# Kernel optimization log

Measured on AMD Instinct MI355X. Metric: run time of the kernel, lower is better.

Reference implementation:

```python
"""Hybrid parallel-mixer decoder trunk (DEPTH layers) with gated branch merge.

Each layer: h = RMSNorm(x); one combined input projection of h whose columns are
partitioned among three token mixers run in parallel on h:
  A) forgetting attention (FoX), 8 heads x 64, cumulative log-forget-gate logit bias, no rotary;
  B) native sparse attention (NSA), 8 query heads / 2 KV groups x 64, compressed + top-k selected
     (gathered) + sliding-window branches, each with its own K/V, mixed by per-head sigmoid gates;
  C) differential attention, 4 heads (two 64-d softmax maps each, 128-d values), learned lambda.
Every branch output is multiplied by a SiLU gate path (Mamba-style widening), projected to
D_MODEL, merged by per-channel sigmoid gates computed from h, then one output projection and a
residual add. Then the per-layer embedding p[i] is projected to D_MODEL, gated by
sigmoid(W x) and added. A final RMSNorm closes the trunk.

Inputs: x (BATCH, SEQ, D_MODEL) f32, p (DEPTH, BATCH, SEQ, 256) f32, positions (BATCH, SEQ) int32,
plus per-layer parameters stacked on a leading DEPTH axis. Output: (BATCH, SEQ, D_MODEL).
"""
import math
import jax, jax.numpy as jnp
from jax import lax
import numpy as np

D_MODEL = 1024
BATCH = 4
SEQ = 4096
DEPTH = 2

PLE_DIM = 256
HEAD_DIM = 64
ROPE_THETA = 10000.0
Q_BLOCK = 128
NEG = -1e30
BIG = 1e30
EPS = 1e-6
H_A = 8
W_A = H_A * HEAD_DIM
FORGET_BIAS_MEAN = 4.0
H_B = 8
G_B = 2
W_B = H_B * HEAD_DIM
KV_B = G_B * HEAD_DIM
L_CMP = 32
CMP_STRIDE = 16
CMP_HIDDEN = 256
L_SEL = 64
TOP_N = 16
SEL_Q_BLOCK = 64
WINDOW = 512
H_C = 4
DH_C = HEAD_DIM
W_C = H_C * 2 * DH_C
N_BRANCH = 3
SPLIT_SIZES = (W_A, W_A, W_A, H_A, W_A,
               W_B, KV_B, KV_B, KV_B, KV_B, KV_B, KV_B, 3 * H_B, W_B,
               2 * H_C * DH_C, 2 * H_C * DH_C, W_C, W_C,
               N_BRANCH * D_MODEL)
N_IN = sum(SPLIT_SIZES)


def rmsnorm(x, g):
    xf = x.astype(jnp.float32)
    y = xf * lax.rsqrt(jnp.mean(xf * xf, axis=-1, keepdims=True) + EPS)
    return (y * g.astype(jnp.float32)).astype(x.dtype)


def rope(t, positions):
    half = t.shape[-1] // 2
    inv_freq = ROPE_THETA ** (-jnp.arange(half, dtype=jnp.float32) / half)
    ang = positions.astype(jnp.float32)[:, :, None, None] * inv_freq
    cos, sin = jnp.cos(ang), jnp.sin(ang)
    tf = t.astype(jnp.float32)
    t1, t2 = tf[..., :half], tf[..., half:]
    return jnp.concatenate([t1 * cos - t2 * sin, t2 * cos + t1 * sin], axis=-1).astype(t.dtype)


def split_cols(proj):
    points = np.cumsum(np.array(SPLIT_SIZES))[:-1].tolist()
    return jnp.split(proj, points, axis=-1)


def forgetting_attention(q, k, v, logf):
    B, S, H, Dh = q.shape
    nb = S // Q_BLOCK
    scale = Dh ** -0.5
    c = jnp.cumsum(logf, axis=1)
    c_keys = c.transpose(0, 2, 1)
    q_blocks = q.reshape(B, nb, Q_BLOCK, H, Dh).transpose(1, 0, 2, 3, 4)
    c_blocks = c.reshape(B, nb, Q_BLOCK, H).transpose(1, 0, 3, 2)
    kpos = jnp.arange(S)

    def block(args):
        n, qi, ci = args
        s = jnp.einsum('bqhd,bkhd->bhqk', qi, k, preferred_element_type=jnp.float32) * scale
        s = s + ci[..., None] - c_keys[:, :, None, :]
        qpos = n * Q_BLOCK + jnp.arange(Q_BLOCK)
        mask = kpos[None, :] <= qpos[:, None]
        prob = jax.nn.softmax(jnp.where(mask, s, NEG), axis=-1)
        return jnp.einsum('bhqk,bkhd->bqhd', prob.astype(v.dtype), v)

    out = lax.map(block, (jnp.arange(nb), q_blocks, c_blocks))
    return out.transpose(1, 0, 2, 3, 4).reshape(B, S, H, Dh)


def compress_blocks(t, pe, w1, b1, w2):
    B, S, G, Dh = t.shape
    n_c = (S - L_CMP) // CMP_STRIDE + 1
    idx = jnp.arange(n_c)[:, None] * CMP_STRIDE + jnp.arange(L_CMP)[None, :]
    blocks = t[:, idx] + pe[None, None, :, None, :]
    flat = blocks.transpose(0, 1, 3, 2, 4).reshape(B, n_c, G, L_CMP * Dh)
    hid = jax.nn.silu(flat @ w1 + b1)
    return hid @ w2


def nsa_attention(q, q_rot, k_cmp, v_cmp, k_sel, v_sel, k_win, v_win, gates):
    B, S, H, Dh = q.shape
    G = k_sel.shape[2]
    hpg = H // G
    scale = Dh ** -0.5
    n_c = k_cmp.shape[1]
    n_sel = S // L_SEL
    top_n = min(TOP_N, n_sel)
    t = jnp.arange(S)

    qg = q.reshape(B, S, G, hpg, Dh)
    s_c = jnp.einsum('bsghd,bcgd->bghsc', qg, k_cmp, preferred_element_type=jnp.float32) * scale
    c_end = jnp.arange(n_c) * CMP_STRIDE + L_CMP - 1
    mask_c = c_end[None, :] <= t[:, None]
    p_c = jax.nn.softmax(jnp.where(mask_c, s_c, NEG), axis=-1) * mask_c
    o_cmp = jnp.einsum('bghsc,bcgd->bsghd', p_c.astype(v_cmp.dtype), v_cmp).reshape(B, S, H, Dh)

    c_start = jnp.arange(n_c) * CMP_STRIDE
    j_start = jnp.arange(n_sel) * L_SEL
    cover = ((c_start[:, None] < j_start[None, :] + L_SEL)
             & (c_start[:, None] + L_CMP > j_start[None, :])).astype(jnp.float32)
    imp = jnp.einsum('bghsc,cj->bgsj', p_c, cover)
    jj = jnp.arange(n_sel)[None, :]
    tb = (t // L_SEL)[:, None]
    valid = jj <= tb
    forced = (jj == 0) | (jj == tb) | (jj == tb - 1)
    score = jnp.where(forced, BIG, jnp.where(valid, imp, -BIG))
    _, sel_idx = lax.top_k(score, top_n)

    ks_blk = k_sel.reshape(B, n_sel, L_SEL, G, Dh).transpose(0, 3, 1, 2, 4)
    vs_blk = v_sel.reshape(B, n_sel, L_SEL, G, Dh).transpose(0, 3, 1, 2, 4)
    nqb = S // SEL_Q_BLOCK
    q_sb = q_rot.reshape(B, nqb, SEL_Q_BLOCK, G, hpg, Dh).transpose(1, 0, 3, 2, 4, 5)
    idx_sb = sel_idx.reshape(B, G, nqb, SEL_Q_BLOCK, top_n).transpose(2, 0, 1, 3, 4)
    bi = jnp.arange(B)[:, None, None, None]
    gi = jnp.arange(G)[None, :, None, None]

    def sel_block(args):
        n, qi, ii = args
        kg = ks_blk[bi, gi, ii]
        vg = vs_blk[bi, gi, ii]
        s = jnp.einsum('bgqhd,bgqnld->bghqnl', qi, kg, preferred_element_type=jnp.float32) * scale
        kpos = ii[..., None] * L_SEL + jnp.arange(L_SEL)
        qpos = n * SEL_Q_BLOCK + jnp.arange(SEL_Q_BLOCK)
        mask = kpos <= qpos[None, None, :, None, None]
        s = jnp.where(mask[:, :, None], s, NEG).reshape(B, G, hpg, SEL_Q_BLOCK, top_n * L_SEL)
        prob = jax.nn.softmax(s, axis=-1).reshape(B, G, hpg, SEL_Q_BLOCK, top_n, L_SEL)
        return jnp.einsum('bghqnl,bgqnld->bqghd', prob.astype(vg.dtype), vg)

    o_sel = lax.map(sel_block, (jnp.arange(nqb), q_sb, idx_sb))
    o_sel = o_sel.transpose(1, 0, 2, 3, 4, 5).reshape(B, S, H, Dh)

    kw_pad = jnp.pad(k_win, ((0, 0), (WINDOW, 0), (0, 0), (0, 0)))
    vw_pad = jnp.pad(v_win, ((0, 0), (WINDOW, 0), (0, 0), (0, 0)))
    nwb = S // Q_BLOCK
    q_wb = q_rot.reshape(B, nwb, Q_BLOCK, G, hpg, Dh).transpose(1, 0, 2, 3, 4, 5)
    ii_ = jnp.arange(Q_BLOCK)[:, None]
    jw = jnp.arange(Q_BLOCK + WINDOW)[None, :]
    band = (jw > ii_) & (jw <= ii_ + WINDOW)

    def win_block(args):
        n, qi = args
        kk = lax.dynamic_slice_in_dim(kw_pad, n * Q_BLOCK, Q_BLOCK + WINDOW, axis=1)
        vv = lax.dynamic_slice_in_dim(vw_pad, n * Q_BLOCK, Q_BLOCK + WINDOW, axis=1)
        s = jnp.einsum('bqghd,bkgd->bghqk', qi, kk, preferred_element_type=jnp.float32) * scale
        mask = band & (n * Q_BLOCK + jw - WINDOW >= 0)
        prob = jax.nn.softmax(jnp.where(mask, s, NEG), axis=-1)
        return jnp.einsum('bghqk,bkgd->bqghd', prob.astype(vv.dtype), vv)

    o_win = lax.map(win_block, (jnp.arange(nwb), q_wb))
    o_win = o_win.transpose(1, 0, 2, 3, 4, 5).reshape(B, S, H, Dh)

    return gates[..., 0:1] * o_cmp + gates[..., 1:2] * o_sel + gates[..., 2:3] * o_win


def differential_attention(q, k, v, lam, lam_init, subln_g):
    B, S, H, _, Dh = q.shape
    nb = S // Q_BLOCK
    scale = Dh ** -0.5
    q_blocks = q.reshape(B, nb, Q_BLOCK, H, 2, Dh).transpose(1, 0, 2, 3, 4, 5)
    kpos = jnp.arange(S)

    def block(args):
        n, qi = args
        s = jnp.einsum('bqhmd,bkhmd->bhmqk', qi, k, preferred_element_type=jnp.float32) * scale
        qpos = n * Q_BLOCK + jnp.arange(Q_BLOCK)
        mask = kpos[None, :] <= qpos[:, None]
        prob = jax.nn.softmax(jnp.where(mask, s, NEG), axis=-1)
        w = prob[:, :, 0] - lam * prob[:, :, 1]
        return jnp.einsum('bhqk,bkhe->bqhe', w.astype(v.dtype), v)

    out = lax.map(block, (jnp.arange(nb), q_blocks))
    out = out.transpose(1, 0, 2, 3, 4).reshape(B, S, H, 2 * Dh)
    return rmsnorm(out, subln_g) * (1.0 - lam_init)


def setup_inputs(seed: int = 0) -> dict:
    key = jax.random.key(seed)
    ks = jax.random.split(key, 24)
    f32 = jnp.float32

    def nrm(k, shape, scale):
        return jax.random.normal(k, shape, f32) * scale

    x = nrm(ks[0], (BATCH, SEQ, D_MODEL), 1.0)
    p = nrm(ks[1], (DEPTH, BATCH, SEQ, PLE_DIM), 1.0)
    offset = jax.random.randint(ks[2], (BATCH, 1), 0, 1024, dtype=jnp.int32)
    positions = offset + jnp.arange(SEQ, dtype=jnp.int32)[None, :]
    return {
        'x': x,
        'p': p,
        'positions': positions,
        'norm_g': 1.0 + nrm(ks[3], (DEPTH, D_MODEL), 0.02),
        'w_in': nrm(ks[4], (DEPTH, D_MODEL, N_IN), D_MODEL ** -0.5),
        'b_forget': FORGET_BIAS_MEAN + nrm(ks[5], (DEPTH, H_A), 0.5),
        'cmp_pe_k': nrm(ks[6], (DEPTH, L_CMP, HEAD_DIM), 0.1),
        'cmp_w1_k': nrm(ks[7], (DEPTH, L_CMP * HEAD_DIM, CMP_HIDDEN), (L_CMP * HEAD_DIM) ** -0.5),
        'cmp_b1_k': nrm(ks[8], (DEPTH, CMP_HIDDEN), 0.01),
        'cmp_w2_k': nrm(ks[9], (DEPTH, CMP_HIDDEN, HEAD_DIM), CMP_HIDDEN ** -0.5),
        'cmp_pe_v': nrm(ks[10], (DEPTH, L_CMP, HEAD_DIM), 0.1),
        'cmp_w1_v': nrm(ks[11], (DEPTH, L_CMP * HEAD_DIM, CMP_HIDDEN), (L_CMP * HEAD_DIM) ** -0.5),
        'cmp_b1_v': nrm(ks[12], (DEPTH, CMP_HIDDEN), 0.01),
        'cmp_w2_v': nrm(ks[13], (DEPTH, CMP_HIDDEN, HEAD_DIM), CMP_HIDDEN ** -0.5),
        'diff_lam': nrm(ks[14], (DEPTH, 4, DH_C), 0.1),
        'diff_subln_g': 1.0 + nrm(ks[15], (DEPTH, 2 * DH_C), 0.02),
        'w_br_a': nrm(ks[16], (DEPTH, W_A, D_MODEL), W_A ** -0.5),
        'w_br_b': nrm(ks[17], (DEPTH, W_B, D_MODEL), W_B ** -0.5),
        'w_br_c': nrm(ks[18], (DEPTH, W_C, D_MODEL), W_C ** -0.5),
        'w_out': nrm(ks[19], (DEPTH, D_MODEL, D_MODEL), D_MODEL ** -0.5),
        'w_ple': nrm(ks[20], (DEPTH, PLE_DIM, D_MODEL), PLE_DIM ** -0.5),
        'w_ple_gate': nrm(ks[21], (DEPTH, D_MODEL, D_MODEL), D_MODEL ** -0.5),
        'final_g': 1.0 + nrm(ks[22], (D_MODEL,), 0.02),
    }


def reference(x, p, positions, norm_g, w_in, b_forget, cmp_pe_k, cmp_w1_k, cmp_b1_k, cmp_w2_k,
              cmp_pe_v, cmp_w1_v, cmp_b1_v, cmp_w2_v, diff_lam, diff_subln_g,
              w_br_a, w_br_b, w_br_c, w_out, w_ple, w_ple_gate, final_g):
    B, S, D = x.shape
    for i in range(DEPTH):
        h = rmsnorm(x, norm_g[i])
        proj = jnp.einsum('bsd,dn->bsn', h, w_in[i])
        (qa, ka, va, fa, za,
         qb, kcb, vcb, ksb, vsb, kwb, vwb, gb, zb,
         qc, kc, vc, zc, mg) = split_cols(proj)

        logf = jax.nn.log_sigmoid(fa.astype(jnp.float32) + b_forget[i].astype(jnp.float32))
        ya = forgetting_attention(qa.reshape(B, S, H_A, HEAD_DIM), ka.reshape(B, S, H_A, HEAD_DIM),
                                  va.reshape(B, S, H_A, HEAD_DIM), logf)
        ya = ya.reshape(B, S, W_A) * jax.nn.silu(za)

        qb = qb.reshape(B, S, H_B, HEAD_DIM)
        qb_rot = rope(qb, positions)
        k_cmp = compress_blocks(kcb.reshape(B, S, G_B, HEAD_DIM), cmp_pe_k[i], cmp_w1_k[i], cmp_b1_k[i], cmp_w2_k[i])
        v_cmp = compress_blocks(vcb.reshape(B, S, G_B, HEAD_DIM), cmp_pe_v[i], cmp_w1_v[i], cmp_b1_v[i], cmp_w2_v[i])
        k_sel = rope(ksb.reshape(B, S, G_B, HEAD_DIM), positions)
        k_win = rope(kwb.reshape(B, S, G_B, HEAD_DIM), positions)
        gates = jax.nn.sigmoid(gb.reshape(B, S, H_B, 3))
        yb = nsa_attention(qb, qb_rot, k_cmp, v_cmp, k_sel, vsb.reshape(B, S, G_B, HEAD_DIM),
                           k_win, vwb.reshape(B, S, G_B, HEAD_DIM), gates)
        yb = yb.reshape(B, S, W_B) * jax.nn.silu(zb)

        qc = rope(qc.reshape(B, S, 2 * H_C, DH_C), positions).reshape(B, S, H_C, 2, DH_C)
        kc = rope(kc.reshape(B, S, 2 * H_C, DH_C), positions).reshape(B, S, H_C, 2, DH_C)
        lam_init = 0.8 - 0.6 * math.exp(-0.3 * i)
        lq1, lk1, lq2, lk2 = diff_lam[i].astype(jnp.float32)
        lam = jnp.exp(jnp.sum(lq1 * lk1)) - jnp.exp(jnp.sum(lq2 * lk2)) + lam_init
        yc = differential_attention(qc, kc, vc.reshape(B, S, H_C, 2 * DH_C), lam, lam_init, diff_subln_g[i])
        yc = yc.reshape(B, S, W_C) * jax.nn.silu(zc)

        g = jax.nn.sigmoid(mg).reshape(B, S, N_BRANCH, D)
        merged = (g[:, :, 0] * (ya @ w_br_a[i]) + g[:, :, 1] * (yb @ w_br_b[i])
                  + g[:, :, 2] * (yc @ w_br_c[i]))
        x = x + merged @ w_out[i]

        x = x + jax.nn.sigmoid(x @ w_ple_gate[i]) * (p[i] @ w_ple[i])
    return rmsnorm(x, final_g)
```

## Files before the change

### kernel.hip

```cpp
#include <hip/hip_runtime.h>
#include <hip/hip_cooperative_groups.h>
#include <cstdio>
#include <cstdint>

typedef unsigned short bf16;
typedef short bf16x8 __attribute__((ext_vector_type(8)));
typedef float f32x4 __attribute__((ext_vector_type(4)));
typedef float f32x16 __attribute__((ext_vector_type(16)));
typedef unsigned u32x4 __attribute__((ext_vector_type(4)));
typedef unsigned u32x2 __attribute__((ext_vector_type(2)));

constexpr int BATCH = 4, SEQ = 4096, DM = 1024, M = BATCH * SEQ, DEPTH = 2, NIN = 8992, NP = 6144;
constexpr float EPS = 1e-6f;
constexpr float LOG2E = 1.4426950408889634f;
constexpr float C2 = 0.125f * LOG2E;
constexpr size_t MiB = 1u << 20;
constexpr size_t OFF_CTL = 0;
constexpr size_t OFF_WIN = 1 * MiB, OFF_WMG = 13 * MiB, OFF_WBR = 19 * MiB, OFF_CW1 = 22 * MiB, OFF_CW2 = 24 * MiB, OFF_CB1 = 24 * MiB + 128 * 1024;
constexpr size_t OFF_WOUT = 25 * MiB, OFF_WPG = 29 * MiB, OFF_WPL = 33 * MiB;
constexpr size_t OFF_XB = 34 * MiB, OFF_ZA = 66 * MiB, OFF_ZB = 82 * MiB, OFF_ZC = 98 * MiB;
constexpr size_t OFF_COS = 114 * MiB, OFF_SIN = 116 * MiB, OFF_PB = 118 * MiB;
constexpr size_t OFF_LOGF = 134 * MiB, OFF_CF = 134 * MiB + 512 * 1024, OFF_GATES = 135 * MiB, OFF_SSP = 136 * MiB + 512 * 1024;
constexpr size_t OFF_KCMP = 136 * MiB + 768 * 1024, OFF_VCMP = 137 * MiB, OFF_SELM = 137 * MiB + 256 * 1024;
constexpr size_t OFF_QA = 139 * MiB, OFF_KA = 155 * MiB, OFF_VA = 171 * MiB, OFF_QB = 187 * MiB, OFF_QC = 203 * MiB, OFF_KC = 219 * MiB, OFF_VC = 235 * MiB;
constexpr size_t OFF_KCB = 251 * MiB, OFF_VCB = 255 * MiB, OFF_KSEL = 259 * MiB, OFF_KWIN = 263 * MiB, OFF_VSEL = 267 * MiB, OFF_VWIN = 271 * MiB;
constexpr size_t WS_NEED = 275 * MiB;
constexpr size_t OFF_G = 139 * MiB, OFF_MERGED = 171 * MiB, OFF_T = 203 * MiB, OFF_X1B = 203 * MiB, OFF_U = 139 * MiB;
constexpr int CTL_LAM = 64;

__device__ __forceinline__ bf16 f2bf(float f) { unsigned u = __float_as_uint(f); return (bf16)((u + 0x7fffu + ((u >> 16) & 1u)) >> 16); }
__device__ __forceinline__ float bf2f(bf16 h) { return __uint_as_float(((unsigned)h) << 16); }
__device__ __forceinline__ unsigned pk2(float lo, float hi) { return (unsigned)f2bf(lo) | ((unsigned)f2bf(hi) << 16); }
__device__ __forceinline__ float sigmoidf_(float x) { return 1.f / (1.f + __expf(-x)); }
__device__ __forceinline__ float siluf_(float x) { return x / (1.f + __expf(-x)); }
__device__ __forceinline__ float logsigmoidf_(float x) { return x >= 0.f ? -log1pf(expf(-x)) : x - log1pf(expf(x)); }

__device__ __forceinline__ int ktile_off(int s, int d) { return (s >> 6) * 4096 + (d >> 3) * 512 + (s & 63) * 8 + (d & 7); }
__device__ __forceinline__ int vtile_off(int s, int d) { return (s >> 6) * 4096 + (d >> 5) * 2048 + ((s & 63) >> 4) * 512 + (s & 15) * 32 + (d & 31); }
__device__ __forceinline__ int v128_off(int s, int d) { return (s >> 6) * 8192 + (d >> 5) * 2048 + ((s & 63) >> 4) * 512 + (s & 15) * 32 + (d & 31); }

template <int W> __device__ __forceinline__ void store_bf(bf16* dst, const float* v) {
    if constexpr (W == 4) { u32x2 o; o.x = pk2(v[0], v[1]); o.y = pk2(v[2], v[3]); *(u32x2*)dst = o; }
    else { u32x4 o; o.x = pk2(v[0], v[1]); o.y = pk2(v[2], v[3]); o.z = pk2(v[4], v[5]); o.w = pk2(v[6], v[7]); *(u32x4*)dst = o; }
}

__device__ __forceinline__ int win_srccol(int n) {
    const int seg = n >> 6, j = n & 63; const int il = ((j & 1) << 5) + (j >> 1);
    if (seg < 8) return 0 + n;
    if (seg < 16) return 512 + (n - 512);
    if (seg < 24) return 1024 + (n - 1024);
    if (seg < 32) return 1544 + (n - 1536);
    if (seg < 40) return 2056 + (seg - 32) * 64 + il;
    if (seg < 42) return 2568 + (n - 2560);
    if (seg < 44) return 2696 + (n - 2688);
    if (seg < 46) return 2824 + (seg - 44) * 64 + il;
    if (seg < 48) return 3080 + (seg - 46) * 64 + il;
    if (seg < 50) return 2952 + (n - 3072);
    if (seg < 52) return 3208 + (n - 3200);
    if (seg < 60) return 3360 + (n - 3328);
    if (seg < 68) return 3872 + (seg - 60) * 64 + il;
    if (seg < 76) return 4384 + (seg - 68) * 64 + il;
    if (seg < 84) return 4896 + (n - 4864);
    if (seg < 92) return 5408 + (n - 5376);
    if (seg == 92) { if (j < 8) return 1536 + j; if (j < 32) return 3336 + (j - 8); return -1; }
    return -1;
}

enum { EPI_INPROJ = 0, EPI_GATE = 1, EPI_BR0 = 2, EPI_BR1 = 3, EPI_BR2 = 4, EPI_OUT = 5, EPI_U = 6, EPI_PLE = 7 };
struct EpiCtx { unsigned char* ws; const float* bfg; const float* xin; float* X; int gi; };

__device__ __forceinline__ float row_rstd(const unsigned char* ws, int row) {
    const f32x4 sp = *(const f32x4*)(ws + OFF_SSP + (size_t)row * 16);
    return rsqrtf(((sp[0] + sp[1]) + (sp[2] + sp[3])) * (1.f / 1024.f) + EPS);
}
template <int W> __device__ __forceinline__ void rope_apply(const unsigned char* ws, int row, int d, float* v) {
    const float* cs = (const float*)(ws + OFF_COS) + (size_t)row * 32 + (d >> 1);
    const float* sn = (const float*)(ws + OFF_SIN) + (size_t)row * 32 + (d >> 1);
#pragma unroll
    for (int j = 0; j < W / 2; ++j) { const float c = cs[j], s = sn[j], x1 = v[2 * j], x2 = v[2 * j + 1]; v[2 * j] = x1 * c - x2 * s; v[2 * j + 1] = x2 * c + x1 * s; }
}

enum { T_QA = 0, T_KA, T_VA, T_ZA, T_QB, T_CB, T_KROPE, T_VSW, T_ZB, T_QC, T_KC, T_VC, T_ZC, T_SPECIAL };
__device__ __forceinline__ int inproj_type(int t) {
    return t < 2 ? T_QA : t < 4 ? T_KA : t < 6 ? T_VA : t < 8 ? T_ZA : t < 10 ? T_QB : t == 10 ? T_CB : t == 11 ? T_KROPE : t == 12 ? T_VSW : t < 15 ? T_ZB : t < 17 ? T_QC : t < 19 ? T_KC : t < 21 ? T_VC : t < 23 ? T_ZC : T_SPECIAL;
}
struct Pre { float rs; float a[8]; float b[8]; };
template <int KIND, int T> __device__ __forceinline__ void pre_load(const EpiCtx& E, int row, int col, Pre& p) {
    unsigned char* ws = E.ws; const size_t idx = (size_t)row * 1024 + col;
    if constexpr (KIND == EPI_INPROJ) {
        p.rs = row_rstd(ws, row);
        if constexpr (T == T_KROPE || T == T_QC || T == T_KC) { const int d = col & 63;
            const f32x4 c = *(const f32x4*)((const float*)(ws + OFF_COS) + (size_t)row * 32 + (d >> 1)), s = *(const f32x4*)((const float*)(ws + OFF_SIN) + (size_t)row * 32 + (d >> 1));
#pragma unroll
            for (int i = 0; i < 4; ++i) { p.a[i] = c[i]; p.b[i] = s[i]; } }
    } else if constexpr (KIND == EPI_GATE) { p.rs = row_rstd(ws, row);
    } else if constexpr (KIND == EPI_BR0 || KIND == EPI_BR1 || KIND == EPI_BR2) {
        const u32x4 g = *(const u32x4*)((const bf16*)(ws + OFF_G) + idx);
#pragma unroll
        for (int i = 0; i < 4; ++i) { p.a[2 * i] = __uint_as_float(g[i] << 16); p.a[2 * i + 1] = __uint_as_float(g[i] & 0xffff0000u); }
        if constexpr (KIND != EPI_BR0) { const float* T_ = (const float*)(ws + OFF_T) + idx; const f32x4 t0 = *(const f32x4*)T_, t1 = *(const f32x4*)(T_ + 4);
#pragma unroll
            for (int i = 0; i < 4; ++i) { p.b[i] = t0[i]; p.b[4 + i] = t1[i]; } }
    } else if constexpr (KIND == EPI_OUT) { const f32x4 t0 = *(const f32x4*)(E.xin + idx), t1 = *(const f32x4*)(E.xin + idx + 4);
#pragma unroll
        for (int i = 0; i < 4; ++i) { p.a[i] = t0[i]; p.a[4 + i] = t1[i]; }
    } else if constexpr (KIND == EPI_PLE) { const f32x4 t0 = *(const f32x4*)(E.X + idx), t1 = *(const f32x4*)(E.X + idx + 4); const float* U = (const float*)(ws + OFF_U) + idx; const f32x4 u0 = *(const f32x4*)U, u1 = *(const f32x4*)(U + 4);
#pragma unroll
        for (int i = 0; i < 4; ++i) { p.a[i] = t0[i]; p.a[4 + i] = t1[i]; p.b[i] = u0[i]; p.b[4 + i] = u1[i]; }
    }
}
__device__ __forceinline__ void st_f32x8(float* dst, const float* v) { f32x4 a = {v[0], v[1], v[2], v[3]}, b = {v[4], v[5], v[6], v[7]}; *(f32x4*)dst = a; *(f32x4*)(dst + 4) = b; }
template <int KIND, int T> __device__ __forceinline__ void emit_fin(const EpiCtx& E, int row, int col, const float* a, const Pre& p) {
    constexpr int W = 8;
    unsigned char* ws = E.ws; const size_t idx = (size_t)row * 1024 + col;
    float v[W];
    if constexpr (KIND == EPI_INPROJ) {
        const float rs = p.rs;
#pragma unroll
        for (int i = 0; i < W; ++i) v[i] = a[i] * rs;
        const int b = row >> 12, s = row & 4095;
        if constexpr (T == T_KROPE || T == T_QC || T == T_KC) {
#pragma unroll
            for (int j = 0; j < 4; ++j) { const float c = p.a[j], sn = p.b[j], x1 = v[2 * j], x2 = v[2 * j + 1]; v[2 * j] = x1 * c - x2 * sn; v[2 * j + 1] = x2 * c + x1 * sn; } }
        if constexpr (T == T_QA) { const int cc = col, h = cc >> 6, d = cc & 63;
#pragma unroll
            for (int i = 0; i < W; ++i) v[i] *= C2;
            store_bf<W>((bf16*)(ws + OFF_QA) + ((size_t)(b * 8 + h) * 4096 + s) * 64 + d, v);
        } else if constexpr (T == T_KA) { const int cc = col - 512, h = cc >> 6, d = cc & 63;
            store_bf<W>((bf16*)(ws + OFF_KA) + (size_t)(b * 8 + h) * 262144 + ktile_off(s, d), v);
        } else if constexpr (T == T_VA) { const int cc = col - 1024, h = cc >> 6, d = cc & 63;
            store_bf<W>((bf16*)(ws + OFF_VA) + (size_t)(b * 8 + h) * 262144 + vtile_off(s, d), v);
        } else if constexpr (T == T_ZA || T == T_ZB || T == T_ZC) { const int cc = col - (T == T_ZA ? 1536 : T == T_ZB ? 3328 : 5376);
#pragma unroll
            for (int i = 0; i < W; ++i) v[i] = siluf_(v[i]);
            store_bf<W>((bf16*)(ws + (T == T_ZA ? OFF_ZA : T == T_ZB ? OFF_ZB : OFF_ZC)) + (size_t)row * 512 + cc, v);
        } else if constexpr (T == T_QB) { const int cc = col - 2048, h = cc >> 6, d = cc & 63;
#pragma unroll
            for (int i = 0; i < W; ++i) v[i] *= C2;
            store_bf<W>((bf16*)(ws + OFF_QB) + ((size_t)(b * 8 + h) * 4096 + s) * 64 + d, v);
        } else if constexpr (T == T_CB) { const int cc = col - 2560, g = (cc >> 6) & 1, d = cc & 63;
            store_bf<W>((bf16*)(ws + (cc < 128 ? OFF_KCB : OFF_VCB)) + ((size_t)(b * 2 + g) * 4096 + s) * 64 + d, v);
        } else if constexpr (T == T_KROPE) { const int cc = col - 2816, g = (cc >> 6) & 1, d = cc & 63;
            store_bf<W>((bf16*)(ws + (cc < 128 ? OFF_KSEL : OFF_KWIN)) + (size_t)(b * 2 + g) * 262144 + ktile_off(s, d), v);
        } else if constexpr (T == T_VSW) { const int cc = col - 3072, g = (cc >> 6) & 1, d = cc & 63;
            store_bf<W>((bf16*)(ws + (cc < 128 ? OFF_VSEL : OFF_VWIN)) + (size_t)(b * 2 + g) * 262144 + vtile_off(s, d), v);
        } else if constexpr (T == T_QC) { const int cc = col - 3840, h = cc >> 6, d = cc & 63;
#pragma unroll
            for (int i = 0; i < W; ++i) v[i] *= C2;
            store_bf<W>((bf16*)(ws + OFF_QC) + ((size_t)(b * 8 + h) * 4096 + s) * 64 + d, v);
        } else if constexpr (T == T_KC) { const int cc = col - 4352, h = cc >> 6, d = cc & 63;
            store_bf<W>((bf16*)(ws + OFF_KC) + (size_t)(b * 8 + h) * 262144 + ktile_off(s, d), v);
        } else if constexpr (T == T_VC) { const int cc = col - 4864, hc = cc >> 7, d = cc & 127;
            store_bf<W>((bf16*)(ws + OFF_VC) + (size_t)(b * 4 + hc) * 524288 + v128_off(s, d), v);
        } else { const int cc = col - 5888;
            if (cc < 8) { float* o = (float*)(ws + OFF_LOGF) + (size_t)row * 8 + cc;
#pragma unroll
                for (int i = 0; i < W; ++i) o[i] = logsigmoidf_(v[i] + E.bfg[cc + i]) * LOG2E;
            } else if (cc < 32) { float* o = (float*)(ws + OFF_GATES) + (size_t)row * 24 + (cc - 8);
#pragma unroll
                for (int i = 0; i < W; ++i) o[i] = sigmoidf_(v[i]);
            }
        }
    } else if constexpr (KIND == EPI_GATE) {
#pragma unroll
        for (int i = 0; i < W; ++i) v[i] = sigmoidf_(a[i] * p.rs);
        store_bf<W>((bf16*)(ws + OFF_G) + idx, v);
    } else if constexpr (KIND == EPI_BR0 || KIND == EPI_BR1 || KIND == EPI_BR2) {
#pragma unroll
        for (int i = 0; i < W; ++i) { v[i] = p.a[i] * a[i]; if (KIND != EPI_BR0) v[i] += p.b[i]; }
        if constexpr (KIND == EPI_BR2) store_bf<W>((bf16*)(ws + OFF_MERGED) + idx, v);
        else st_f32x8((float*)(ws + OFF_T) + idx, v);
    } else if constexpr (KIND == EPI_OUT) {
#pragma unroll
        for (int i = 0; i < W; ++i) v[i] = p.a[i] + a[i];
        st_f32x8(E.X + idx, v);
        store_bf<W>((bf16*)(ws + OFF_X1B) + idx, v);
    } else if constexpr (KIND == EPI_U) {
        st_f32x8((float*)(ws + OFF_U) + idx, a);
    } else if constexpr (KIND == EPI_PLE) {
#pragma unroll
        for (int i = 0; i < W; ++i) v[i] = p.a[i] + sigmoidf_(a[i]) * p.b[i];
        st_f32x8(E.X + idx, v);
        store_bf<W>((bf16*)(ws + OFF_XB) + idx, v);
    }
}

template <int MODE> __device__ __forceinline__ void d_convT(bool active, int bx, int by, int vt, float (*tile)[65], const float* src, int ld, int K, bf16* dst, const float* kscale) {
    const int n0 = bx * 64, k0 = by * 64, tx = vt & 63, ty = vt >> 6;
    const int n = n0 + tx;
    int sc;
    if (MODE == 0) sc = n; else if (MODE == 1) sc = win_srccol(n); else sc = (n & ~63) + ((n & 1) << 5) + ((n & 63) >> 1);
    if (active) {
#pragma unroll 4
        for (int i = 0; i < 16; ++i) { const int kk = 4 * i + ty; float v = 0.f; if (sc >= 0) { v = src[(size_t)(k0 + kk) * ld + sc]; if (kscale) v *= kscale[k0 + kk]; } tile[tx][kk] = v; }
    }
    __syncthreads();
    if (active) {
#pragma unroll
        for (int p = 0; p < 2; ++p) { const int it = vt + 256 * p, r = it >> 3, c = it & 7; const float* t = &tile[r][8 * c];
            u32x4 o; o.x = pk2(t[0], t[1]); o.y = pk2(t[2], t[3]); o.z = pk2(t[4], t[5]); o.w = pk2(t[6], t[7]);
            *(u32x4*)(dst + (size_t)(n0 + r) * K + k0 + 8 * c) = o; }
    }
    __syncthreads();
}
__device__ __forceinline__ void d_xprep(int vb, int vt, const float* x, unsigned char* ws) {
    const int row = vb * 4 + (vt >> 6), lane = vt & 63;
    const f32x4* xr = (const f32x4*)(x + (size_t)row * 1024) + lane; float ss = 0.f;
    bf16* o = (bf16*)(ws + OFF_XB) + (size_t)row * 1024;
#pragma unroll
    for (int j = 0; j < 4; ++j) { const f32x4 v = xr[64 * j]; ss += (v[0] * v[0] + v[1] * v[1]) + (v[2] * v[2] + v[3] * v[3]); float t[4] = {v[0], v[1], v[2], v[3]}; store_bf<4>(o + 256 * j + 4 * lane, t); }
#pragma unroll
    for (int of = 1; of < 64; of <<= 1) ss += __shfl_xor(ss, of);
    if (lane == 0) { f32x4 s = {ss, 0.f, 0.f, 0.f}; *(f32x4*)(ws + OFF_SSP + (size_t)row * 16) = s; }
}
__device__ __forceinline__ void d_sumsq(int vb, int vt, const float* x, unsigned char* ws) {
    const int row = vb * 4 + (vt >> 6), lane = vt & 63;
    const f32x4* xr = (const f32x4*)(x + (size_t)row * 1024) + lane; float ss = 0.f;
#pragma unroll
    for (int j = 0; j < 4; ++j) { const f32x4 v = xr[64 * j]; ss += (v[0] * v[0] + v[1] * v[1]) + (v[2] * v[2] + v[3] * v[3]); }
#pragma unroll
    for (int of = 1; of < 64; of <<= 1) ss += __shfl_xor(ss, of);
    if (lane == 0) { f32x4 s = {ss, 0.f, 0.f, 0.f}; *(f32x4*)(ws + OFF_SSP + (size_t)row * 16) = s; }
}
__device__ __forceinline__ void d_rope_table(int vb, int vt, const int* pos, unsigned char* ws) {
    const int idx = vb * 256 + vt, row = idx >> 5, i = idx & 31;
    const float inv = exp2f(-(float)i * (13.287712379549449f / 32.f));
    const float ang = (float)pos[row] * inv;
    float s, c; sincosf(ang, &s, &c);
    ((float*)(ws + OFF_COS))[idx] = c; ((float*)(ws + OFF_SIN))[idx] = s;
}
__device__ __forceinline__ void d_pconv(int vb, int vt, const float* p, unsigned char* ws) {
    const size_t i = ((size_t)vb * 256 + vt) * 4;
    const f32x4 v = *(const f32x4*)(p + i); float t[4] = {v[0], v[1], v[2], v[3]}; store_bf<4>((bf16*)(ws + OFF_PB) + i, t);
}
constexpr size_t OFF_CBPART = OFF_CTL + 65536;
__device__ __forceinline__ void d_cb1_part(int u, int vt, const float* pe_k, const float* w1_k, const float* pe_v, const float* w1_v, unsigned char* ws) {
    const int kv = u >> 4, kc = u & 15, j = vt;
    const float* pe = (kv ? pe_v : pe_k) + 128 * kc; const float* w1 = (kv ? w1_v : w1_k) + (size_t)(128 * kc) * 256 + j;
    float acc = 0.f;
#pragma unroll 16
    for (int k = 0; k < 128; ++k) acc += pe[k] * w1[(size_t)k * 256];
    ((float*)(ws + OFF_CBPART))[(kv * 16 + kc) * 256 + j] = acc;
}
__device__ __forceinline__ void d_cb1_sum(int vt, const float* b1_k, const float* b1_v, unsigned char* ws) {
    const int kv = vt >> 8, j = vt & 255; float acc = (kv ? b1_v : b1_k)[j];
#pragma unroll
    for (int kc = 0; kc < 16; ++kc) acc += ((const float*)(ws + OFF_CBPART))[(kv * 16 + kc) * 256 + j];
    ((float*)(ws + OFF_CB1))[kv * 256 + j] = acc;
}
__device__ __forceinline__ void d_lam(int vt, const float* dl, unsigned char* ws, int l) {
    if (vt == 0) { float s1 = 0.f, s2 = 0.f; for (int i = 0; i < 64; ++i) { s1 += dl[i] * dl[64 + i]; s2 += dl[128 + i] * dl[192 + i]; }
        const float li = 0.8f - 0.6f * expf(-0.3f * (float)l); ((float*)(ws + OFF_CTL))[CTL_LAM + l] = expf(s1) - expf(s2) + li; }
}
__device__ __forceinline__ void d_cumsum(int vb, int vt, unsigned char* ws) {
    const int bh = vb, b = bh >> 3, h = bh & 7, lane = vt;
    const float* lf = (const float*)(ws + OFF_LOGF) + ((size_t)(b * 4096 + 64 * lane)) * 8 + h;
    float s = 0.f;
    for (int i = 0; i < 64; ++i) s += lf[i * 8];
    float incl = s;
#pragma unroll
    for (int of = 1; of < 64; of <<= 1) { const float t = __shfl_up(incl, of); if (lane >= of) incl += t; }
    float run = incl - s;
    float* cf = (float*)(ws + OFF_CF) + (size_t)bh * 4096 + 64 * lane;
    for (int i = 0; i < 64; ++i) { run += lf[i * 8]; cf[i] = run; }
}
__device__ __forceinline__ void d_compress(bool active, int vb, int vt, float* hid, unsigned char* ws) {
    const int c = vb & 255, bg = (vb >> 8) & 7, kv = vb >> 11, j = vt;
    bf16* dstK = (bf16*)(ws + OFF_KCMP) + (size_t)bg * 16384; bf16* dstV = (bf16*)(ws + OFF_VCMP) + (size_t)bg * 16384;
    const bool pad = (c == 255);
    if (active && pad) { if (j < 64) { if (kv == 0) dstK[ktile_off(c, j)] = 0; else dstV[vtile_off(c, j)] = 0; } }
    if (active && !pad) {
        const bf16* src = (const bf16*)(ws + (kv ? OFF_VCB : OFF_KCB)) + ((size_t)bg * 4096 + 16 * c) * 64;
        const bf16* w = (const bf16*)(ws + OFF_CW1) + (size_t)(kv * 256 + j) * 2048;
        float acc = ((const float*)(ws + OFF_CB1))[kv * 256 + j];
        for (int k = 0; k < 2048; k += 8) { const bf16x8 a = *(const bf16x8*)(src + k), bb = *(const bf16x8*)(w + k);
#pragma unroll
            for (int i = 0; i < 8; ++i) acc += bf2f((bf16)a[i]) * bf2f((bf16)bb[i]); }
        hid[j] = bf2f(f2bf(siluf_(acc)));
    }
    __syncthreads();
    if (active && !pad && j < 64) { const bf16* w2 = (const bf16*)(ws + OFF_CW2) + (size_t)(kv * 64 + j) * 256; float o = 0.f;
        for (int k = 0; k < 256; ++k) o += hid[k] * bf2f(w2[k]);
        if (kv == 0) dstK[ktile_off(c, j)] = f2bf(o); else dstV[vtile_off(c, j)] = f2bf(o); }
    __syncthreads();
}
__device__ __forceinline__ void d_fox(int vb, int vt, unsigned char* ws) {
    const int bh = (vb & 31), b = bh >> 3, h = bh & 7, t = (vb >> 5) * 64 + vt, tmax = (vb >> 5) * 64 + 63;
    const bf16* Q = (const bf16*)(ws + OFF_QA) + ((size_t)bh * 4096 + t) * 64;
    const bf16* Kb = (const bf16*)(ws + OFF_KA) + (size_t)bh * 262144; const bf16* Vb = (const bf16*)(ws + OFF_VA) + (size_t)bh * 262144;
    const float* cf = (const float*)(ws + OFF_CF) + (size_t)bh * 4096;
    float q[64], o[64];
#pragma unroll
    for (int d = 0; d < 64; ++d) { q[d] = bf2f(Q[d]); o[d] = 0.f; }
    const float ci = cf[t]; float m = -1e30f, l = 0.f;
    for (int j = 0; j <= tmax; ++j) {
        float s = 0.f;
#pragma unroll
        for (int d = 0; d < 64; ++d) s += q[d] * bf2f(Kb[ktile_off(j, d)]);
        s += ci - cf[j];
        if (j <= t) { const float mn = fmaxf(m, s), al = exp2f(m - mn), p = exp2f(s - mn); l = l * al + p; m = mn;
#pragma unroll
            for (int d = 0; d < 64; ++d) o[d] = o[d] * al + p * bf2f(Vb[vtile_off(j, d)]); }
    }
    const float il = 1.f / l; bf16* Y = (bf16*)(ws + OFF_ZA) + (size_t)(b * 4096 + t) * 512 + h * 64;
#pragma unroll
    for (int d = 0; d < 64; ++d) Y[d] = f2bf(o[d] * il * bf2f(Y[d]));
}
__device__ __forceinline__ void d_diff(int vb, int vt, float (*res)[129], unsigned char* ws, const float* subg, int l) {
    const int bhc = (vb & 15), b = bhc >> 2, hc = bhc & 3, t = (vb >> 4) * 64 + vt, tmax = (vb >> 4) * 64 + 63;
    const float lam = ((const float*)(ws + OFF_CTL))[CTL_LAM + l], lam_init = 0.8f - 0.6f * expf(-0.3f * (float)l);
    const bf16* Vb = (const bf16*)(ws + OFF_VC) + (size_t)bhc * 524288;
    for (int dh = 0; dh < 2; ++dh) {
        for (int mp = 0; mp < 2; ++mp) {
            const int hh = b * 8 + hc * 2 + mp;
            const bf16* Q = (const bf16*)(ws + OFF_QC) + ((size_t)hh * 4096 + t) * 64; const bf16* Kb = (const bf16*)(ws + OFF_KC) + (size_t)hh * 262144;
            float q[64], o[64];
#pragma unroll
            for (int d = 0; d < 64; ++d) { q[d] = bf2f(Q[d]); o[d] = 0.f; }
            float m = -1e30f, ls = 0.f;
            for (int j = 0; j <= tmax; ++j) {
                float s = 0.f;
#pragma unroll
                for (int d = 0; d < 64; ++d) s += q[d] * bf2f(Kb[ktile_off(j, d)]);
                if (j <= t) { const float mn = fmaxf(m, s), al = exp2f(m - mn), p = exp2f(s - mn); ls = ls * al + p; m = mn;
#pragma unroll
                    for (int d = 0; d < 64; ++d) o[d] = o[d] * al + p * bf2f(Vb[v128_off(j, dh * 64 + d)]); }
            }
            const float il = 1.f / ls;
#pragma unroll
            for (int d = 0; d < 64; ++d) { if (mp == 0) res[vt][dh * 64 + d] = o[d] * il; else res[vt][dh * 64 + d] -= lam * o[d] * il; }
        }
    }
    float ss = 0.f;
    for (int d = 0; d < 128; ++d) { const float v = res[vt][d]; ss += v * v; }
    const float rs = rsqrtf(ss * (1.f / 128.f) + EPS) * (1.f - lam_init);
    bf16* Y = (bf16*)(ws + OFF_ZC) + (size_t)(b * 4096 + t) * 512 + hc * 128;
    for (int d = 0; d < 128; ++d) Y[d] = f2bf(res[vt][d] * rs * subg[d] * bf2f(Y[d]));
}
__device__ __forceinline__ void d_nsa_topk(int vb, int vt, float (*imp)[65], unsigned char* ws) {
    const int bg = (vb & 7), b = bg >> 1, g = bg & 1, tb = (vb >> 3), t = tb * 64 + vt;
    for (int j = 0; j < 64; ++j) imp[vt][j] = 0.f;
    const int nv = (t >= 31) ? ((t - 31) >> 4) + 1 : 0, nvmax = ((tb * 64 + 63 - 31) >> 4) + 1;
    const bf16* Kc = (const bf16*)(ws + OFF_KCMP) + (size_t)bg * 16384;
    for (int hq = 0; hq < 4; ++hq) {
        const int h = g * 4 + hq;
        const bf16* Q = (const bf16*)(ws + OFF_QB) + ((size_t)(b * 8 + h) * 4096 + t) * 64;
        float q[64];
#pragma unroll
        for (int d = 0; d < 64; ++d) q[d] = bf2f(Q[d]);
        float m = -1e30f, ls = 0.f;
        for (int c = 0; c < nvmax; ++c) { float s = 0.f;
#pragma unroll
            for (int d = 0; d < 64; ++d) s += q[d] * bf2f(Kc[ktile_off(c, d)]);
            if (c < nv) { const float mn = fmaxf(m, s); ls = ls * exp2f(m - mn) + exp2f(s - mn); m = mn; } }
        const float il = nv > 0 ? 1.f / ls : 0.f;
        for (int c = 0; c < nvmax; ++c) { float s = 0.f;
#pragma unroll
            for (int d = 0; d < 64; ++d) s += q[d] * bf2f(Kc[ktile_off(c, d)]);
            if (c < nv) { const float p = exp2f(s - m) * il; imp[vt][c >> 2] += p; if ((c & 3) == 3 && (c >> 2) + 1 < 64) imp[vt][(c >> 2) + 1] += p; } }
    }
    for (int j = 0; j < 64; ++j) { const bool forced = (j == 0) || (j == tb) || (j == tb - 1), valid = j <= tb; const float v = imp[vt][j];
        imp[vt][j] = forced ? 1e30f : (valid ? v : -1e30f); }
    unsigned long long mask = 0ull;
    for (int j = 0; j < 64; ++j) { const float sj = imp[vt][j]; int rank = 0;
        for (int k = 0; k < 64; ++k) { const float sk = imp[vt][k]; rank += (sk > sj || (sk == sj && k < j)) ? 1 : 0; }
        if (rank < 16) mask |= (1ull << j); }
    ((unsigned long long*)(ws + OFF_SELM))[(size_t)bg * 4096 + t] = mask;
}
__device__ __forceinline__ void d_nsa_attn(int vb, int vt, float (*yl)[65], unsigned char* ws) {
    const int bh = (vb & 31), b = bh >> 3, h = bh & 7, g = h >> 2, bg = b * 2 + g, tb = (vb >> 5), t = tb * 64 + vt, row = b * 4096 + t;
    const bf16* Q = (const bf16*)(ws + OFF_QB) + ((size_t)bh * 4096 + t) * 64;
    float q[64], o[64];
#pragma unroll
    for (int d = 0; d < 64; ++d) { q[d] = bf2f(Q[d]); yl[vt][d] = 0.f; }
    const float* gt = (const float*)(ws + OFF_GATES) + (size_t)row * 24 + h * 3;
    const float g0 = gt[0], g1 = gt[1], g2 = gt[2];
    { const int nv = (t >= 31) ? ((t - 31) >> 4) + 1 : 0, nvmax = ((tb * 64 + 63 - 31) >> 4) + 1;
      const bf16* Kc = (const bf16*)(ws + OFF_KCMP) + (size_t)bg * 16384; const bf16* Vc = (const bf16*)(ws + OFF_VCMP) + (size_t)bg * 16384;
      float m = -1e30f, ls = 0.f;
#pragma unroll
      for (int d = 0; d < 64; ++d) o[d] = 0.f;
      for (int c = 0; c < nvmax; ++c) { float s = 0.f;
#pragma unroll
          for (int d = 0; d < 64; ++d) s += q[d] * bf2f(Kc[ktile_off(c, d)]);
          if (c < nv) { const float mn = fmaxf(m, s), al = exp2f(m - mn), p = exp2f(s - mn); ls = ls * al + p; m = mn;
#pragma unroll
              for (int d = 0; d < 64; ++d) o[d] = o[d] * al + p * bf2f(Vc[vtile_off(c, d)]); } }
      const float il = nv > 0 ? g0 / ls : 0.f;
#pragma unroll
      for (int d = 0; d < 64; ++d) yl[vt][d] += o[d] * il; }
    { const float* cs = (const float*)(ws + OFF_COS) + (size_t)row * 32; const float* sn = (const float*)(ws + OFF_SIN) + (size_t)row * 32;
#pragma unroll
      for (int i = 0; i < 32; ++i) { const float c = cs[i], s = sn[i], x1 = q[2 * i], x2 = q[2 * i + 1]; q[2 * i] = bf2f(f2bf(x1 * c - x2 * s)); q[2 * i + 1] = bf2f(f2bf(x2 * c + x1 * s)); } }
    { const unsigned long long mask = ((const unsigned long long*)(ws + OFF_SELM))[(size_t)bg * 4096 + t];
      const bf16* Kb = (const bf16*)(ws + OFF_KSEL) + (size_t)bg * 262144; const bf16* Vb = (const bf16*)(ws + OFF_VSEL) + (size_t)bg * 262144;
      float m = -1e30f, ls = 0.f;
#pragma unroll
      for (int d = 0; d < 64; ++d) o[d] = 0.f;
      for (int j = 0; j <= tb; ++j) { const bool sel = (mask >> j) & 1ull;
          for (int kk = 0; kk < 64; ++kk) { const int kp = j * 64 + kk; float s = 0.f;
#pragma unroll
              for (int d = 0; d < 64; ++d) s += q[d] * bf2f(Kb[ktile_off(kp, d)]);
              if (sel && kp <= t) { const float mn = fmaxf(m, s), al = exp2f(m - mn), p = exp2f(s - mn); ls = ls * al + p; m = mn;
#pragma unroll
                  for (int d = 0; d < 64; ++d) o[d] = o[d] * al + p * bf2f(Vb[vtile_off(kp, d)]); } } }
      const float il = g1 / ls;
#pragma unroll
      for (int d = 0; d < 64; ++d) yl[vt][d] += o[d] * il; }
    { const bf16* Kb = (const bf16*)(ws + OFF_KWIN) + (size_t)bg * 262144; const bf16* Vb = (const bf16*)(ws + OFF_VWIN) + (size_t)bg * 262144;
      float m = -1e30f, ls = 0.f;
#pragma unroll
      for (int d = 0; d < 64; ++d) o[d] = 0.f;
      const int k_lo = max(0, tb * 64 - 511), k_hi = tb * 64 + 63;
      for (int kp = k_lo; kp <= k_hi; ++kp) { float s = 0.f;
#pragma unroll
          for (int d = 0; d < 64; ++d) s += q[d] * bf2f(Kb[ktile_off(kp, d)]);
          if (kp <= t && kp > t - 512) { const float mn = fmaxf(m, s), al = exp2f(m - mn), p = exp2f(s - mn); ls = ls * al + p; m = mn;
#pragma unroll
              for (int d = 0; d < 64; ++d) o[d] = o[d] * al + p * bf2f(Vb[vtile_off(kp, d)]); } }
      const float il = g2 / ls;
#pragma unroll
      for (int d = 0; d < 64; ++d) yl[vt][d] += o[d] * il; }
    bf16* Y = (bf16*)(ws + OFF_ZB) + (size_t)row * 512 + h * 64;
#pragma unroll
    for (int d = 0; d < 64; ++d) Y[d] = f2bf(yl[vt][d] * bf2f(Y[d]));
}
__device__ __forceinline__ void d_final(int vb, int vt, float* X, const float* g) {
    const int row = vb * 4 + (vt >> 6), lane = vt & 63;
    f32x4* xr = (f32x4*)(X + (size_t)row * 1024) + lane; f32x4 v[4]; float ss = 0.f;
#pragma unroll
    for (int j = 0; j < 4; ++j) { v[j] = xr[64 * j]; ss += (v[j][0] * v[j][0] + v[j][1] * v[j][1]) + (v[j][2] * v[j][2] + v[j][3] * v[j][3]); }
#pragma unroll
    for (int of = 1; of < 64; of <<= 1) ss += __shfl_xor(ss, of);
    const float rs = rsqrtf(ss * (1.f / 1024.f) + EPS);
#pragma unroll
    for (int j = 0; j < 4; ++j) { const f32x4 gg = *((const f32x4*)g + 64 * j + lane); xr[64 * j] = v[j] * rs * gg; }
}


namespace pg8 {
#define PG8_LAS __attribute__((address_space(3)))
typedef unsigned short bf16_t;
typedef short bf16x8 __attribute__((ext_vector_type(8)));
typedef float f32x4 __attribute__((ext_vector_type(4)));
typedef unsigned u32x4 __attribute__((ext_vector_type(4)));
constexpr int BM = 256, BK = 64, HALF = 128, HTB = HALF * BK * 2  , STAGE_BYTES = 8 * HTB, NXCD = 8, WGM = 8;

__host__ __device__ __forceinline__ int lds_byte(int r, int c) { const int st = (r >> 4) * 2 + (c >> 5), rr = r & 15, cc = c & 31, ob = rr * 64 + cc * 2; return st * 1024 + (ob ^ (((ob >> 9) & 1) << 5)); }
__host__ __device__ __forceinline__ void stage_rc(int b, int& R, int& C) { const int st = b / 1024, sb = b % 1024, swz = sb ^ (((sb >> 9) & 1) << 5); R = (st >> 1) * 16 + swz / 64; C = (st & 1) * 32 + (swz % 64) / 2; }
__host__ __device__ __forceinline__ int perm32(int rho) { const int n = rho >> 4, i = rho & 15; return 8 * (i >> 2) + 4 * n + (i & 3); }

struct Unit { int pm, pn; };
struct Gemm { const bf16_t* A; const bf16_t* Bt; int M, N, K; };

struct StaticOrder {
    int nM, nN, nwg, G, c;
    __host__ __device__ void init(int M, int N, int G_, int c_) { nM = M / BM; nN = N / BM; nwg = nM * nN; G = G_; c = c_; }
    __host__ __device__ bool next(int i, Unit& u) const {
        const long L = (long)i * G + c; if (L >= nwg) return false;
        int wgid = (int)L; { const int q = nwg / NXCD, r = nwg % NXCD, xcd = wgid % NXCD, off = wgid / NXCD; wgid = (xcd < r ? xcd * (q + 1) : r * (q + 1) + (xcd - r) * q) + off; }
        const int nig = WGM * nN, gid = wgid / nig, fm = gid * WGM, gsz = (nM - fm) < WGM ? (nM - fm) : WGM;
        u.pm = fm + ((wgid % nig) % gsz); u.pn = (wgid % nig) / gsz; return true;
    }
    __device__ __forceinline__ void a_ready(const Unit&) const {}
    __device__ __forceinline__ void done(const Unit&) const {}
};

__device__ __forceinline__ unsigned cvt_pk_bf16(float lo, float hi) { unsigned r; asm volatile("v_cvt_pk_bf16_f32 %0, %1, %2" : "=v"(r) : "v"(lo), "v"(hi)); return r; }
typedef float f32x2 __attribute__((ext_vector_type(2)));
template <class Epi, class Sched, bool ALIGN_EPI = false, bool SP2 = false>
__device__ __forceinline__ void gemm_phase(PG8_LAS unsigned char* lds, const Gemm g, const Sched& S, const Epi& E) {
    int tid_o = threadIdx.x; asm volatile("" : "+v"(tid_o));
    const int tid = tid_o, wid = __builtin_amdgcn_readfirstlane(tid >> 6), lane = tid & 63, wr = wid >> 2, wc = wid & 3, fr = lane & 15, fq = lane >> 4;
    const int K = g.K, nt = K / BK;
    unsigned voffA[2], voffB[2];
#pragma unroll
    for (int i = 0; i < 2; ++i) { int R, C; stage_rc(tid * 16 + i * 8192, R, C); const int Rb = Epi::PERM ? ((R & ~31) + perm32(R & 31)) : R;
        voffA[i] = (unsigned)(R * K + C) * 2u; voffB[i] = (unsigned)(Rb * K + C) * 2u; }
    const size_t kstep = (size_t)(BK * 2);
    const size_t hstep = (size_t)HALF * K * 2;
    const size_t tstep = 2 * hstep;
    const unsigned ldsw = (unsigned)wid * 1024u;
    const int aoff = lds_byte(wr * 64 + fr, fq * 8), boff = lds_byte(wc * 32 + fr, fq * 8);
#define PG8_SA(b, h) (((b) * 2 + (h)) * HTB)
#define PG8_SB(b, h) ((4 + (b) * 2 + (h)) * HTB)
#define PG8_STAGE(bufoff, gbase, voff) do { _Pragma("unroll") for (int _i = 0; _i < 2; ++_i) \
        __builtin_amdgcn_global_load_lds((const unsigned*)((const char*)(gbase) + (voff)[_i]), (PG8_LAS unsigned*)(lds + (bufoff) + ldsw + _i * 8192), 16, 0, 0); } while (0)
#define PG8_LDA(dst, b, h) do { _Pragma("unroll") for (int m = 0; m < 4; ++m) _Pragma("unroll") for (int k = 0; k < 2; ++k) dst[m][k] = *(const PG8_LAS bf16x8*)(lds + PG8_SA(b, h) + aoff + m * 2048 + k * 1024); } while (0)
#define PG8_LDB(dst, b, h) do { _Pragma("unroll") for (int n = 0; n < 2; ++n) _Pragma("unroll") for (int k = 0; k < 2; ++k) dst[n][k] = *(const PG8_LAS bf16x8*)(lds + PG8_SB(b, h) + boff + n * 2048 + k * 1024); } while (0)
#define PG8_MMA(ai, bj, At, Bt) do { __builtin_amdgcn_s_setprio(1); _Pragma("unroll") for (int m = 0; m < 4; ++m) _Pragma("unroll") for (int n = 0; n < 2; ++n) _Pragma("unroll") for (int k = 0; k < 2; ++k) \
        acc[ai][bj][m][n] = __builtin_amdgcn_mfma_f32_16x16x32_bf16(Bt[n][k], At[m][k], acc[ai][bj][m][n], 0, 0, 0); __builtin_amdgcn_s_setprio(0); } while (0)
#define PG8_WAIT_V(n) asm volatile("s_waitcnt vmcnt(" #n ")" ::: "memory")
#define PG8_WAIT_L(n) asm volatile("s_waitcnt lgkmcnt(" #n ")" ::: "memory")
#define PG8_BAR __builtin_amdgcn_s_barrier()
#define PG8_SCHED __builtin_amdgcn_sched_barrier(0)
    Unit cur, nxt; int ui = 0;
    if (!S.next(0, cur)) return;
    f32x4 acc[2][2][4][2];
#pragma unroll
    for (int a = 0; a < 2; ++a)
#pragma unroll
        for (int b = 0; b < 2; ++b)
#pragma unroll
            for (int m = 0; m < 4; ++m)
#pragma unroll
                for (int n = 0; n < 2; ++n) acc[a][b][m][n] = (f32x4){0.f, 0.f, 0.f, 0.f};
    bf16x8 At[4][2], B0[2][2], B1[2][2];
    const char* cA = (const char*)g.A + (size_t)cur.pm * tstep; const char* cB = (const char*)g.Bt + (size_t)cur.pn * tstep;
    S.a_ready(cur);
    if constexpr (SP2) {
        PG8_STAGE(PG8_SB(0, 0), cB, voffB); PG8_STAGE(PG8_SB(0, 1), cB + hstep, voffB); PG8_STAGE(PG8_SA(0, 0), cA, voffA); PG8_STAGE(PG8_SA(0, 1), cA + hstep, voffA);
        if (wr == 1) PG8_BAR;
        PG8_WAIT_V(2); PG8_BAR;
        PG8_STAGE(PG8_SB(1, 0), cB + kstep, voffB); PG8_STAGE(PG8_SA(1, 0), cA + kstep, voffA); PG8_STAGE(PG8_SB(1, 1), cB + hstep + kstep, voffB);
        PG8_WAIT_V(6); PG8_BAR;
    } else {
        PG8_STAGE(PG8_SB(0, 0), cB, voffB); PG8_STAGE(PG8_SA(0, 0), cA, voffA); PG8_STAGE(PG8_SB(0, 1), cB + hstep, voffB); PG8_STAGE(PG8_SA(0, 1), cA + hstep, voffA);
        if (wr == 1) PG8_BAR;
        PG8_WAIT_V(4); PG8_BAR;
        PG8_STAGE(PG8_SB(1, 0), cB + kstep, voffB); PG8_STAGE(PG8_SA(1, 0), cA + kstep, voffA); PG8_STAGE(PG8_SB(1, 1), cB + hstep + kstep, voffB);
        PG8_WAIT_V(6); PG8_BAR;
    }
    for (;;) {
        const bool has_next = S.next(ui + 1, nxt);
        const char* nA = has_next ? (const char*)g.A + (size_t)nxt.pm * tstep : cA; const char* nB = has_next ? (const char*)g.Bt + (size_t)nxt.pn * tstep : cB;
        for (int t = 0; t < nt; t += 2) {
            const bool last = (t == nt - 2);
            const char* a1 = cA + (size_t)(t + 1) * kstep;
            const char* a2 = last ? nA : cA + (size_t)(t + 2) * kstep; const char* b2 = last ? nB : cB + (size_t)(t + 2) * kstep;
            const char* a3 = a2 + kstep; const char* b3 = b2 + kstep;
            if (last && has_next) S.a_ready(nxt);
            if constexpr (SP2) {
            PG8_LDB(B0, 0, 0); PG8_LDB(B1, 0, 1); PG8_SCHED; PG8_LDA(At, 0, 0); PG8_STAGE(PG8_SA(1, 1), a1 + hstep, voffA);
            PG8_WAIT_V(8); PG8_WAIT_L(0); PG8_BAR; PG8_MMA(0, 0, At, B0); PG8_MMA(0, 1, At, B1); PG8_BAR; PG8_SCHED;
            PG8_LDA(At, 0, 1); PG8_STAGE(PG8_SB(0, 0), b2, voffB); PG8_STAGE(PG8_SB(0, 1), b2 + hstep, voffB); PG8_STAGE(PG8_SA(0, 0), a2, voffA);
            PG8_WAIT_V(8); PG8_WAIT_L(0); PG8_BAR; PG8_MMA(1, 0, At, B0); PG8_MMA(1, 1, At, B1); PG8_BAR; PG8_SCHED;
            PG8_LDB(B0, 1, 0); PG8_LDB(B1, 1, 1); PG8_SCHED; PG8_LDA(At, 1, 0); PG8_STAGE(PG8_SA(0, 1), a2 + hstep, voffA);
            PG8_WAIT_V(8); PG8_WAIT_L(0); PG8_BAR; PG8_MMA(0, 0, At, B0); PG8_MMA(0, 1, At, B1); PG8_BAR; PG8_SCHED;
            PG8_LDA(At, 1, 1); PG8_STAGE(PG8_SB(1, 0), b3, voffB); PG8_STAGE(PG8_SB(1, 1), b3 + hstep, voffB); PG8_STAGE(PG8_SA(1, 0), a3, voffA);
            PG8_WAIT_V(8); PG8_WAIT_L(0); PG8_BAR; PG8_MMA(1, 0, At, B0); PG8_MMA(1, 1, At, B1); PG8_BAR; PG8_SCHED;
            } else {
            PG8_LDB(B0, 0, 0); PG8_SCHED; PG8_LDA(At, 0, 0); PG8_STAGE(PG8_SA(1, 1), a1 + hstep, voffA);
            PG8_WAIT_L(8); PG8_BAR; PG8_WAIT_L(0); PG8_MMA(0, 0, At, B0); PG8_BAR; PG8_SCHED;
            PG8_LDB(B1, 0, 1); PG8_STAGE(PG8_SB(0, 0), b2, voffB);
            PG8_BAR; PG8_WAIT_L(0); PG8_MMA(0, 1, At, B1); PG8_BAR;
            PG8_LDA(At, 0, 1); PG8_STAGE(PG8_SA(0, 0), a2, voffA);
            PG8_BAR; PG8_WAIT_L(0); PG8_MMA(1, 0, At, B0); PG8_BAR; PG8_SCHED;
            PG8_STAGE(PG8_SB(0, 1), b2 + hstep, voffB);
            PG8_WAIT_V(6); PG8_BAR; PG8_MMA(1, 1, At, B1); PG8_BAR;
            PG8_LDB(B0, 1, 0); PG8_SCHED; PG8_LDA(At, 1, 0); PG8_STAGE(PG8_SA(0, 1), a2 + hstep, voffA);
            PG8_WAIT_L(8); PG8_BAR; PG8_WAIT_L(0); PG8_MMA(0, 0, At, B0); PG8_BAR; PG8_SCHED;
            PG8_LDB(B1, 1, 1); PG8_STAGE(PG8_SB(1, 0), b3, voffB);
            PG8_BAR; PG8_WAIT_L(0); PG8_MMA(0, 1, At, B1); PG8_BAR;
            PG8_LDA(At, 1, 1); PG8_STAGE(PG8_SA(1, 0), a3, voffA);
            PG8_BAR; PG8_WAIT_L(0); PG8_MMA(1, 0, At, B0); PG8_BAR; PG8_SCHED;
            PG8_STAGE(PG8_SB(1, 1), b3 + hstep, voffB);
            PG8_WAIT_V(6); PG8_BAR; PG8_MMA(1, 1, At, B1); PG8_BAR;
            }
        }
        if constexpr (ALIGN_EPI) { if (wr == 0) PG8_BAR; }
        if constexpr (!Epi::AFTER_DRAIN) { E(acc, cur, wr, wc, fr, fq); S.done(cur); }
        if (!has_next) break;
#pragma unroll
        for (int a = 0; a < 2; ++a)
#pragma unroll
            for (int b = 0; b < 2; ++b)
#pragma unroll
                for (int m = 0; m < 4; ++m)
#pragma unroll
                    for (int n = 0; n < 2; ++n) acc[a][b][m][n] = (f32x4){0.f, 0.f, 0.f, 0.f};
        cur = nxt; cA = nA; cB = nB; ++ui;
        if constexpr (ALIGN_EPI) { if (wr == 1) PG8_BAR; }
    }
    PG8_WAIT_V(0);
    if constexpr (!ALIGN_EPI) { if (wr == 0) PG8_BAR; }
    PG8_BAR;
    if constexpr (Epi::AFTER_DRAIN) { E.fused(acc, cur, wr, wc, fr, fq, lds, wid, lane); S.done(cur); }
#undef PG8_SA
#undef PG8_SB
#undef PG8_STAGE
#undef PG8_LDA
#undef PG8_LDB
#undef PG8_MMA
#undef PG8_WAIT_V
#undef PG8_WAIT_L
#undef PG8_BAR
#undef PG8_SCHED
}
}

template <int KIND> struct EpiFast {
    static constexpr bool PERM = true, AFTER_DRAIN = false;
    EpiCtx E;
    template <int T, int AI, int MH> __device__ __forceinline__ void grp(const pg8::f32x4 (&acc)[2][2][4][2], int row0, int col0) const {
        Pre p00, p01, p10, p11;
        const int r0 = row0 + AI * 128 + (2 * MH) * 16, r1 = r0 + 16;
        pre_load<KIND, T>(E, r0, col0, p00); pre_load<KIND, T>(E, r0, col0 + 128, p01); pre_load<KIND, T>(E, r1, col0, p10); pre_load<KIND, T>(E, r1, col0 + 128, p11);
        { const pg8::f32x4 v0 = acc[AI][0][2 * MH][0], v1 = acc[AI][0][2 * MH][1]; float v[8] = {v0[0], v0[1], v0[2], v0[3], v1[0], v1[1], v1[2], v1[3]}; emit_fin<KIND, T>(E, r0, col0, v, p00); }
        { const pg8::f32x4 v0 = acc[AI][1][2 * MH][0], v1 = acc[AI][1][2 * MH][1]; float v[8] = {v0[0], v0[1], v0[2], v0[3], v1[0], v1[1], v1[2], v1[3]}; emit_fin<KIND, T>(E, r0, col0 + 128, v, p01); }
        { const pg8::f32x4 v0 = acc[AI][0][2 * MH + 1][0], v1 = acc[AI][0][2 * MH + 1][1]; float v[8] = {v0[0], v0[1], v0[2], v0[3], v1[0], v1[1], v1[2], v1[3]}; emit_fin<KIND, T>(E, r1, col0, v, p10); }
        { const pg8::f32x4 v0 = acc[AI][1][2 * MH + 1][0], v1 = acc[AI][1][2 * MH + 1][1]; float v[8] = {v0[0], v0[1], v0[2], v0[3], v1[0], v1[1], v1[2], v1[3]}; emit_fin<KIND, T>(E, r1, col0 + 128, v, p11); }
        asm volatile("" ::: "memory");
    }
    template <int T> __device__ __forceinline__ void run(const pg8::f32x4 (&acc)[2][2][4][2], int row0, int col0) const {
        grp<T, 0, 0>(acc, row0, col0); grp<T, 0, 1>(acc, row0, col0); grp<T, 1, 0>(acc, row0, col0); grp<T, 1, 1>(acc, row0, col0);
    }
    __device__ __forceinline__ void operator()(const pg8::f32x4 (&acc)[2][2][4][2], const pg8::Unit& u, int wr, int wc, int fr, int fq) const {
        const int row0 = u.pm * 256 + wr * 64 + fr, col0 = u.pn * 256 + wc * 32 + 8 * fq;
        if constexpr (KIND == EPI_INPROJ) {
            switch (inproj_type(u.pn)) {
                case T_QA: run<T_QA>(acc, row0, col0); break;
                case T_KA: run<T_KA>(acc, row0, col0); break;
                case T_VA: run<T_VA>(acc, row0, col0); break;
                case T_ZA: run<T_ZA>(acc, row0, col0); break;
                case T_QB: run<T_QB>(acc, row0, col0); break;
                case T_CB: run<T_CB>(acc, row0, col0); break;
                case T_KROPE: run<T_KROPE>(acc, row0, col0); break;
                case T_VSW: run<T_VSW>(acc, row0, col0); break;
                case T_ZB: run<T_ZB>(acc, row0, col0); break;
                case T_QC: run<T_QC>(acc, row0, col0); break;
                case T_KC: run<T_KC>(acc, row0, col0); break;
                case T_VC: run<T_VC>(acc, row0, col0); break;
                case T_ZC: run<T_ZC>(acc, row0, col0); break;
                default: run<T_SPECIAL>(acc, row0, col0); break;
            }
        } else run<0>(acc, row0, col0);
    }
};
#define FAST_GEMM(KIND, Aptr, Bptr, N_, K_, ALIGN) do { pg8::Gemm g_{(const pg8::bf16_t*)(Aptr), (const pg8::bf16_t*)(Bptr), M, (N_), (K_)}; pg8::StaticOrder S_; S_.init(M, (N_), (int)gridDim.x, (int)blockIdx.x); \
        EpiFast<KIND> Ep_{E}; pg8::gemm_phase<EpiFast<KIND>, pg8::StaticOrder, ALIGN, true>((PG8_LAS unsigned char*)lds, g_, S_, Ep_); } while (0)

#define LAS __attribute__((address_space(3)))
typedef short s16x4 __attribute__((ext_vector_type(4)));
typedef short v4i16_t __attribute__((ext_vector_type(4)));
typedef LAS const char* lds_cptr;
constexpr int A_KRING = 0, A_VRING = 49152, A_CFRING = 98304, A_MISC = 104448;
constexpr int A_SLOT = 16384;
constexpr int A_IMP = A_MISC, A_SELM = A_MISC + 16384, A_UMASK = A_SELM + 512, A_SEQ = A_UMASK + 16, A_WQ = A_SEQ + 80;
__device__ __forceinline__ void glds16(const void* gsrc, unsigned lds_dst) { unsigned keep;
    asm volatile("s_mov_b32 %0, m0\n\ts_mov_b32 m0, %2\n\ts_nop 0\n\tglobal_load_lds_dwordx4 %1, off\n\ts_mov_b32 m0, %0" : "=&s"(keep) : "v"(gsrc), "s"(lds_dst) : "memory"); }
__device__ __forceinline__ void glds4(const void* gsrc, unsigned lds_dst) { unsigned keep;
    asm volatile("s_mov_b32 %0, m0\n\ts_mov_b32 m0, %2\n\ts_nop 0\n\tglobal_load_lds_dword %1, off\n\ts_mov_b32 m0, %0" : "=&s"(keep) : "v"(gsrc), "s"(lds_dst) : "memory"); }
#define A_WAIT_BAR(N) asm volatile("s_waitcnt vmcnt(" #N ") lgkmcnt(0)\n\ts_barrier" ::: "memory")
__device__ __forceinline__ s16x4 vtr(lds_cptr p) { return __builtin_bit_cast(s16x4, __builtin_amdgcn_ds_read_tr16_b64_v4i16((LAS v4i16_t*)p)); }
__device__ __forceinline__ unsigned cvtpk(float lo, float hi) { typedef float f2 __attribute__((ext_vector_type(2))); typedef __bf16 b2 __attribute__((ext_vector_type(2))); f2 v = {lo, hi}; b2 b = __builtin_convertvector(v, b2); return __builtin_bit_cast(unsigned, b); }
__device__ __forceinline__ int crow(int r, int hi) { return (r & 3) + 8 * (r >> 2) + 4 * hi; }

template <int NDB> struct FlashSt { f32x16 o[NDB]; float m, l; };
template <int NDB> __device__ __forceinline__ void flash_init(FlashSt<NDB>& st) {
#pragma unroll
    for (int i = 0; i < NDB; ++i)
#pragma unroll
        for (int r = 0; r < 16; ++r) st.o[i][r] = 0.f;
    st.m = -1e30f; st.l = 0.f;
}
template <int NDB> __device__ __forceinline__ void flash_init3(FlashSt<NDB>& st) { flash_init<NDB>(st); st.m = 0.f; }
__device__ __forceinline__ void qk_tile(f32x16& p0, f32x16& p1, lds_cptr kslot, const bf16x8 (&qf)[4], int r32, int hi) {
    const lds_cptr kb = kslot + hi * 1024 + r32 * 16;
    bf16x8 ka[4], kc[4];
#pragma unroll
    for (int d0 = 0; d0 < 4; ++d0) { ka[d0] = *(const LAS bf16x8*)(kb + d0 * 2048); kc[d0] = *(const LAS bf16x8*)(kb + d0 * 2048 + 512); }
#pragma unroll
    for (int d0 = 0; d0 < 4; ++d0) {
        p0 = __builtin_amdgcn_mfma_f32_32x32x16_bf16(ka[d0], qf[d0], p0, 0, 0, 0);
        p1 = __builtin_amdgcn_mfma_f32_32x32x16_bf16(kc[d0], qf[d0], p1, 0, 0, 0);
    }
}
__device__ __forceinline__ float xhalf_max(float a) {
    auto rr = __builtin_amdgcn_permlane32_swap(__float_as_uint(a), __float_as_uint(a), false, false);
    return fmaxf(__uint_as_float(rr[0]), __uint_as_float(rr[1]));
}
__device__ __forceinline__ float rowmax32(const f32x16& p0, const f32x16& p1) {
    float a = fmaxf(p0[0], p1[0]);
#pragma unroll
    for (int r = 1; r < 16; ++r) a = fmaxf(a, fmaxf(p0[r], p1[r]));
    return xhalf_max(a);
}
template <int NDB> __device__ __forceinline__ void pv_tile(f32x16 (&o)[NDB], lds_cptr vslot_l, const f32x16& p0, const f32x16& p1) {
    bf16x8 pf[4];
    { u32x4 w;
      w.x = cvtpk(p0[0], p0[1]); w.y = cvtpk(p0[2], p0[3]); w.z = cvtpk(p0[4], p0[5]); w.w = cvtpk(p0[6], p0[7]); pf[0] = __builtin_bit_cast(bf16x8, w);
      w.x = cvtpk(p0[8], p0[9]); w.y = cvtpk(p0[10], p0[11]); w.z = cvtpk(p0[12], p0[13]); w.w = cvtpk(p0[14], p0[15]); pf[1] = __builtin_bit_cast(bf16x8, w);
      w.x = cvtpk(p1[0], p1[1]); w.y = cvtpk(p1[2], p1[3]); w.z = cvtpk(p1[4], p1[5]); w.w = cvtpk(p1[6], p1[7]); pf[2] = __builtin_bit_cast(bf16x8, w);
      w.x = cvtpk(p1[8], p1[9]); w.y = cvtpk(p1[10], p1[11]); w.z = cvtpk(p1[12], p1[13]); w.w = cvtpk(p1[14], p1[15]); pf[3] = __builtin_bit_cast(bf16x8, w); }
#pragma unroll
    for (int db = 0; db < NDB; ++db) {
        bf16x8 vf[4];
#pragma unroll
        for (int ks = 0; ks < 4; ++ks) { const s16x4 lo = vtr(vslot_l + db * 4096 + ks * 1024), hh = vtr(vslot_l + db * 4096 + ks * 1024 + 512);
            vf[ks] = (bf16x8){lo[0], lo[1], lo[2], lo[3], hh[0], hh[1], hh[2], hh[3]}; }
#pragma unroll
        for (int ks = 0; ks < 4; ++ks) o[db] = __builtin_amdgcn_mfma_f32_32x32x16_bf16(vf[ks], pf[ks], o[db], 0, 0, 0);
    }
}
template <int NDB> __device__ __forceinline__ void flash_update(FlashSt<NDB>& st, f32x16& p0, f32x16& p1, lds_cptr vslot_l) {
    const float rm = rowmax32(p0, p1);
    const float mn = fmaxf(st.m, rm), alpha = __builtin_amdgcn_exp2f(st.m - mn);
    st.m = mn;
    float ls = 0.f;
#pragma unroll
    for (int r = 0; r < 16; ++r) { p0[r] = __builtin_amdgcn_exp2f(p0[r] - mn); p1[r] = __builtin_amdgcn_exp2f(p1[r] - mn); ls += p0[r] + p1[r]; }
    st.l = st.l * alpha + ls;
#pragma unroll
    for (int db = 0; db < NDB; ++db)
#pragma unroll
        for (int r = 0; r < 16; ++r) st.o[db][r] *= alpha;
    pv_tile<NDB>(st.o, vslot_l, p0, p1);
}
__device__ __forceinline__ int lane_vbase(int lane) { return ((lane >> 4) & 1) * 32 + (lane & 3) * 8 + (4 * (lane >> 5) + ((lane & 15) >> 2)) * 64; }
#define DSR128(dst, addr, off) asm volatile("ds_read_b128 %0, %1 offset:%c2" : "=v"(dst) : "v"(addr), "i"(off) : "memory")
#define DSRTR(dst, addr, off) asm volatile("ds_read_b64_tr_b16 %0, %1 offset:%c2" : "=v"(dst) : "v"(addr), "i"(off) : "memory")
#define LGKM_WAIT0() do { asm volatile("s_waitcnt lgkmcnt(0)" ::: "memory"); __builtin_amdgcn_sched_barrier(0); } while (0)
__device__ __forceinline__ void qk_tile2(f32x16& p0, f32x16& p1, unsigned kaddr, const bf16x8 (&qf)[4]) {
    bf16x8 ka0, ka1, ka2, ka3, kc0, kc1, kc2, kc3;
    DSR128(ka0, kaddr, 0); DSR128(kc0, kaddr, 512); DSR128(ka1, kaddr, 2048); DSR128(kc1, kaddr, 2560);
    DSR128(ka2, kaddr, 4096); DSR128(kc2, kaddr, 4608); DSR128(ka3, kaddr, 6144); DSR128(kc3, kaddr, 6656);
    LGKM_WAIT0();
    p0 = __builtin_amdgcn_mfma_f32_32x32x16_bf16(ka0, qf[0], p0, 0, 0, 0); p1 = __builtin_amdgcn_mfma_f32_32x32x16_bf16(kc0, qf[0], p1, 0, 0, 0);
    p0 = __builtin_amdgcn_mfma_f32_32x32x16_bf16(ka1, qf[1], p0, 0, 0, 0); p1 = __builtin_amdgcn_mfma_f32_32x32x16_bf16(kc1, qf[1], p1, 0, 0, 0);
    p0 = __builtin_amdgcn_mfma_f32_32x32x16_bf16(ka2, qf[2], p0, 0, 0, 0); p1 = __builtin_amdgcn_mfma_f32_32x32x16_bf16(kc2, qf[2], p1, 0, 0, 0);
    p0 = __builtin_amdgcn_mfma_f32_32x32x16_bf16(ka3, qf[3], p0, 0, 0, 0); p1 = __builtin_amdgcn_mfma_f32_32x32x16_bf16(kc3, qf[3], p1, 0, 0, 0);
}
struct VFr { s16x4 lo[8], hi[8]; };
template <int DB0> __device__ __forceinline__ void v_issue(VFr& f, unsigned vaddr) {
    DSRTR(f.lo[0], vaddr, DB0 * 4096 + 0);    DSRTR(f.hi[0], vaddr, DB0 * 4096 + 512);
    DSRTR(f.lo[1], vaddr, DB0 * 4096 + 1024); DSRTR(f.hi[1], vaddr, DB0 * 4096 + 1536);
    DSRTR(f.lo[2], vaddr, DB0 * 4096 + 2048); DSRTR(f.hi[2], vaddr, DB0 * 4096 + 2560);
    DSRTR(f.lo[3], vaddr, DB0 * 4096 + 3072); DSRTR(f.hi[3], vaddr, DB0 * 4096 + 3584);
    DSRTR(f.lo[4], vaddr, DB0 * 4096 + 4096); DSRTR(f.hi[4], vaddr, DB0 * 4096 + 4608);
    DSRTR(f.lo[5], vaddr, DB0 * 4096 + 5120); DSRTR(f.hi[5], vaddr, DB0 * 4096 + 5632);
    DSRTR(f.lo[6], vaddr, DB0 * 4096 + 6144); DSRTR(f.hi[6], vaddr, DB0 * 4096 + 6656);
    DSRTR(f.lo[7], vaddr, DB0 * 4096 + 7168); DSRTR(f.hi[7], vaddr, DB0 * 4096 + 7680);
}
#define VFRAG(f, i) ((bf16x8){(f).lo[i][0], (f).lo[i][1], (f).lo[i][2], (f).lo[i][3], (f).hi[i][0], (f).hi[i][1], (f).hi[i][2], (f).hi[i][3]})
__device__ __forceinline__ void pv2(f32x16& oa, f32x16& ob, const VFr& f, const bf16x8 (&pf)[4]) {
    oa = __builtin_amdgcn_mfma_f32_32x32x16_bf16(VFRAG(f, 0), pf[0], oa, 0, 0, 0); ob = __builtin_amdgcn_mfma_f32_32x32x16_bf16(VFRAG(f, 4), pf[0], ob, 0, 0, 0);
    oa = __builtin_amdgcn_mfma_f32_32x32x16_bf16(VFRAG(f, 1), pf[1], oa, 0, 0, 0); ob = __builtin_amdgcn_mfma_f32_32x32x16_bf16(VFRAG(f, 5), pf[1], ob, 0, 0, 0);
    oa = __builtin_amdgcn_mfma_f32_32x32x16_bf16(VFRAG(f, 2), pf[2], oa, 0, 0, 0); ob = __builtin_amdgcn_mfma_f32_32x32x16_bf16(VFRAG(f, 6), pf[2], ob, 0, 0, 0);
    oa = __builtin_amdgcn_mfma_f32_32x32x16_bf16(VFRAG(f, 3), pf[3], oa, 0, 0, 0); ob = __builtin_amdgcn_mfma_f32_32x32x16_bf16(VFRAG(f, 7), pf[3], ob, 0, 0, 0);
}
__device__ __forceinline__ void pack_p(bf16x8 (&pf)[4], const f32x16& p0, const f32x16& p1) {
    u32x4 w;
    w.x = cvtpk(p0[0], p0[1]); w.y = cvtpk(p0[2], p0[3]); w.z = cvtpk(p0[4], p0[5]); w.w = cvtpk(p0[6], p0[7]); pf[0] = __builtin_bit_cast(bf16x8, w);
    w.x = cvtpk(p0[8], p0[9]); w.y = cvtpk(p0[10], p0[11]); w.z = cvtpk(p0[12], p0[13]); w.w = cvtpk(p0[14], p0[15]); pf[1] = __builtin_bit_cast(bf16x8, w);
    w.x = cvtpk(p1[0], p1[1]); w.y = cvtpk(p1[2], p1[3]); w.z = cvtpk(p1[4], p1[5]); w.w = cvtpk(p1[6], p1[7]); pf[2] = __builtin_bit_cast(bf16x8, w);
    w.x = cvtpk(p1[8], p1[9]); w.y = cvtpk(p1[10], p1[11]); w.z = cvtpk(p1[12], p1[13]); w.w = cvtpk(p1[14], p1[15]); pf[3] = __builtin_bit_cast(bf16x8, w);
}
template <int NDB> __device__ __forceinline__ void flash_update2(FlashSt<NDB>& st, f32x16& p0, f32x16& p1, unsigned vaddr) {
    VFr vf; v_issue<0>(vf, vaddr);
    const float rm = rowmax32(p0, p1);
    const float mn = fmaxf(st.m, rm), alpha = __builtin_amdgcn_exp2f(st.m - mn);
    st.m = mn;
    float ls = 0.f;
#pragma unroll
    for (int r = 0; r < 16; ++r) { p0[r] = __builtin_amdgcn_exp2f(p0[r] - mn); p1[r] = __builtin_amdgcn_exp2f(p1[r] - mn); ls += p0[r] + p1[r]; }
    st.l = st.l * alpha + ls;
#pragma unroll
    for (int db = 0; db < NDB; ++db)
#pragma unroll
        for (int r = 0; r < 16; ++r) st.o[db][r] *= alpha;
    bf16x8 pf[4]; pack_p(pf, p0, p1);
    LGKM_WAIT0();
    pv2(st.o[0], st.o[1], vf, pf);
    if constexpr (NDB == 4) { v_issue<2>(vf, vaddr); LGKM_WAIT0(); pv2(st.o[2], st.o[3], vf, pf); }
}
__device__ __forceinline__ float max3_(float a, float b, float c) { float r; asm("v_max3_f32 %0, %1, %2, %3" : "=v"(r) : "v"(a), "v"(b), "v"(c)); return r; }
__device__ __forceinline__ float rowmax32_asm(const f32x16& p0, const f32x16& p1) {
    float a = max3_(p0[0], p0[1], p1[0]), b = max3_(p0[2], p0[3], p1[1]); a = max3_(a, p1[2], p1[3]);
#pragma unroll
    for (int r = 4; r < 16; r += 4) { a = max3_(a, p0[r], p0[r + 1]); b = max3_(b, p0[r + 2], p0[r + 3]); a = max3_(a, p1[r], p1[r + 1]); b = max3_(b, p1[r + 2], p1[r + 3]); }
    float m; asm("v_max_f32_e32 %0, %1, %2" : "=v"(m) : "v"(a), "v"(b));
    auto rr = __builtin_amdgcn_permlane32_swap(__float_as_uint(m), __float_as_uint(m), false, false);
    float o; asm("v_max_f32_e32 %0, %1, %2" : "=v"(o) : "v"(__uint_as_float(rr[0])), "v"(__uint_as_float(rr[1]))); return o;
}
constexpr float FA_THR = 8.f;
template <int NDB> __device__ __forceinline__ bool flash_update3(FlashSt<NDB>& st, f32x16& p0, f32x16& p1, unsigned vaddr) {
    VFr vf; v_issue<0>(vf, vaddr);
    asm volatile("s_nop 15\n\ts_nop 7" : "+v"(p0), "+v"(p1));
    const float rm = rowmax32_asm(p0, p1);
    bool moved = false;
    if (__builtin_expect(__builtin_amdgcn_ballot_w64(rm > FA_THR) != 0ull, 0)) {
        const float dl = fmaxf(rm, 0.f), f = __builtin_amdgcn_exp2f(-dl);
        st.m += dl; st.l *= f;
#pragma unroll
        for (int r = 0; r < 16; ++r) { p0[r] -= dl; p1[r] -= dl; }
#pragma unroll
        for (int db = 0; db < NDB; ++db)
#pragma unroll
            for (int r = 0; r < 16; ++r) st.o[db][r] *= f;
        moved = true;
    }
    float ls = 0.f;
#pragma unroll
    for (int r = 0; r < 16; ++r) { p0[r] = __builtin_amdgcn_exp2f(p0[r]); p1[r] = __builtin_amdgcn_exp2f(p1[r]); ls += p0[r] + p1[r]; }
    st.l += ls;
    bf16x8 pf[4]; pack_p(pf, p0, p1);
    LGKM_WAIT0();
    pv2(st.o[0], st.o[1], vf, pf);
    if constexpr (NDB == 4) { v_issue<2>(vf, vaddr); LGKM_WAIT0(); pv2(st.o[2], st.o[3], vf, pf); }
    return moved;
}
__device__ __forceinline__ void pv_only2(f32x16 (&o)[2], unsigned vaddr, const f32x16& p0, const f32x16& p1) {
    VFr vf; v_issue<0>(vf, vaddr); bf16x8 pf[4]; pack_p(pf, p0, p1); LGKM_WAIT0(); pv2(o[0], o[1], vf, pf);
}

__device__ __forceinline__ void fox_unit(unsigned char* lds, unsigned char* ws, int bh, int qb, int dry = 0) {
    int tid_o = threadIdx.x; asm volatile("" : "+v"(tid_o));
    const int tid = tid_o, lane = tid & 63, wid = __builtin_amdgcn_readfirstlane(tid >> 6), r32 = lane & 31, hi = lane >> 5;
    const unsigned lds0 = (unsigned)(uintptr_t)lds;
    const lds_cptr L = (lds_cptr)lds;
    const int qrow = 256 * qb + 32 * wid + r32, wrow0 = 256 * qb + 32 * wid;
    const int NTl = 4 * (qb + 1);
    const char* Kg = (const char*)(ws + OFF_KA) + (size_t)bh * 524288 + wid * 1024 + lane * 16;
    const char* Vg = (const char*)(ws + OFF_VA) + (size_t)bh * 524288 + wid * 1024 + lane * 16;
    const char* Cg = (const char*)(ws + OFF_CF) + (size_t)bh * 16384 + lane * 4;
    const unsigned kdst = (unsigned)__builtin_amdgcn_readfirstlane(lds0 + A_KRING + wid * 1024), vdst = (unsigned)__builtin_amdgcn_readfirstlane(lds0 + A_VRING + wid * 1024),
                   cdst = (unsigned)__builtin_amdgcn_readfirstlane(lds0 + A_CFRING + wid * 256);
#define FOX_DMA(t, slot) do { glds16(Kg + (size_t)(t) * 8192, kdst + (slot) * A_SLOT); glds16(Vg + (size_t)(t) * 8192, vdst + (slot) * A_SLOT); glds4(Cg + (size_t)(t) * 256, cdst + (slot) * 2048); } while (0)
    asm volatile("s_waitcnt vmcnt(0)" ::: "memory");
    FOX_DMA(0, 0); FOX_DMA(1, 1);
    bf16x8 qf[4];
    { const bf16* Q = (const bf16*)(ws + OFF_QA) + ((size_t)bh * 4096 + qrow) * 64 + 8 * hi;
#pragma unroll
      for (int d0 = 0; d0 < 4; ++d0) qf[d0] = *(const bf16x8*)(Q + 16 * d0); }
    FlashSt<2> st; flash_init3<2>(st);
    const int vb = lane_vbase(lane);
    const unsigned kaddr0 = lds0 + A_KRING + hi * 1024 + r32 * 16, vaddr0 = lds0 + A_VRING + vb;
    asm volatile("" : "+v"(qf[0]), "+v"(qf[1]), "+v"(qf[2]), "+v"(qf[3]));
    asm volatile("s_waitcnt vmcnt(0)" ::: "memory");
    asm volatile("s_barrier" ::: "memory");
    int slot = 0;
    for (int t = 0; t < NTl; ++t) {
        const int s2 = (slot >= 1) ? slot - 1 : 2;
        if (t + 2 < NTl) FOX_DMA(t + 2, s2);
        if (64 * t <= wrow0 + 31 && dry != 4) {
            f32x16 p0, p1;
            { const unsigned ca = lds0 + A_CFRING + slot * 2048 + wid * 256 + 16 * hi; f32x4 c0, c1, c2, c3, c4, c5, c6, c7;
              DSR128(c0, ca, 0); DSR128(c1, ca, 32); DSR128(c2, ca, 64); DSR128(c3, ca, 96); DSR128(c4, ca, 128); DSR128(c5, ca, 160); DSR128(c6, ca, 192); DSR128(c7, ca, 224);
              LGKM_WAIT0();
              p0 = __builtin_shufflevector(__builtin_shufflevector(c0, c1, 0, 1, 2, 3, 4, 5, 6, 7), __builtin_shufflevector(c2, c3, 0, 1, 2, 3, 4, 5, 6, 7), 0, 1, 2, 3, 4, 5, 6, 7, 8, 9, 10, 11, 12, 13, 14, 15);
              p1 = __builtin_shufflevector(__builtin_shufflevector(c4, c5, 0, 1, 2, 3, 4, 5, 6, 7), __builtin_shufflevector(c6, c7, 0, 1, 2, 3, 4, 5, 6, 7), 0, 1, 2, 3, 4, 5, 6, 7, 8, 9, 10, 11, 12, 13, 14, 15);
              p0 = p0 - st.m; p1 = p1 - st.m; }
            qk_tile2(p0, p1, kaddr0 + slot * A_SLOT, qf);
            if (64 * t + 63 > wrow0) {
                const int kb = 64 * t + 4 * hi;
#pragma unroll
                for (int r = 0; r < 16; ++r) { const int kv = kb + (r & 3) + 8 * (r >> 2); if (kv > qrow) p0[r] = -INFINITY; if (kv + 32 > qrow) p1[r] = -INFINITY; }
            }
            if (dry != 3) (void)flash_update3<2>(st, p0, p1, vaddr0 + slot * A_SLOT); else { st.o[0] += p0; st.o[1] += p1; }
        }
        if (dry == 2) { asm volatile("s_waitcnt lgkmcnt(0)\n\ts_barrier" ::: "memory"); } else if (t + 2 < NTl) { A_WAIT_BAR(3); } else { A_WAIT_BAR(0); }
        slot = (slot == 2) ? 0 : slot + 1;
    }
#undef FOX_DMA
    const float lt = st.l + __shfl_xor(st.l, 32), il = 1.f / lt;
    const int b = bh >> 3, h = bh & 7;
    bf16* Y = (bf16*)(ws + OFF_ZA) + (size_t)(b * 4096 + qrow) * 512 + h * 64;
    bf16* Yd = dry ? (bf16*)(ws + OFF_SELM) + (tid * 64) : Y;
#pragma unroll
    for (int db = 0; db < 2; ++db)
#pragma unroll
        for (int rq = 0; rq < 4; ++rq) { bf16* yp = Y + 32 * db + 8 * rq + 4 * hi; bf16* yo = Yd + 32 * db + 8 * rq + 4 * hi; const u32x2 z = *(const u32x2*)yp;
            const float z0 = __uint_as_float(z.x << 16), z1 = __uint_as_float(z.x & 0xffff0000u), z2 = __uint_as_float(z.y << 16), z3 = __uint_as_float(z.y & 0xffff0000u);
            u32x2 o; o.x = pk2(st.o[db][4 * rq] * il * z0, st.o[db][4 * rq + 1] * il * z1); o.y = pk2(st.o[db][4 * rq + 2] * il * z2, st.o[db][4 * rq + 3] * il * z3);
            *(u32x2*)yo = o; }
}

__device__ __forceinline__ void diff_unit(unsigned char* lds, unsigned char* ws, int bhc, int qb, const float* subg, float lam, float lam_init, bool dry = false) {
    int tid_o = threadIdx.x; asm volatile("" : "+v"(tid_o));
    const int tid = tid_o, lane = tid & 63, wid = __builtin_amdgcn_readfirstlane(tid >> 6), r32 = lane & 31, hi = lane >> 5;
    const int map = wid >> 2, wl = wid & 3;
    const unsigned lds0 = (unsigned)(uintptr_t)lds;
    const lds_cptr L = (lds_cptr)lds;
    const int b = bhc >> 2, hc = bhc & 3;
    const int qrow = 128 * qb + 32 * wl + r32, wrow0 = 128 * qb + 32 * wl;
    const int NTl = 2 * (qb + 1);
    const char* Kg = (const char*)(ws + OFF_KC) + (size_t)(b * 8 + hc * 2) * 524288 + wid * 1024 + lane * 16;
    const char* Vg = (const char*)(ws + OFF_VC) + (size_t)bhc * 1048576 + wid * 1024 + lane * 16;
    const unsigned kdst = (unsigned)__builtin_amdgcn_readfirstlane(lds0 + A_KRING + wid * 1024), vdst = (unsigned)__builtin_amdgcn_readfirstlane(lds0 + A_VRING + wid * 1024);
#define DIFF_DMA(t, slot) do { glds16(Kg + (size_t)(t) * 8192, kdst + (slot) * A_SLOT); glds16(Kg + 524288 + (size_t)(t) * 8192, kdst + (slot) * A_SLOT + 8192); \
        glds16(Vg + (size_t)(t) * 16384, vdst + (slot) * A_SLOT); glds16(Vg + (size_t)(t) * 16384 + 8192, vdst + (slot) * A_SLOT + 8192); } while (0)
    asm volatile("s_waitcnt vmcnt(0)" ::: "memory");
    DIFF_DMA(0, 0); DIFF_DMA(1, 1);
    bf16x8 qf[4];
    { const bf16* Q = (const bf16*)(ws + OFF_QC) + ((size_t)(b * 8 + hc * 2 + map) * 4096 + qrow) * 64 + 8 * hi;
#pragma unroll
      for (int d0 = 0; d0 < 4; ++d0) qf[d0] = *(const bf16x8*)(Q + 16 * d0); }
    FlashSt<4> st; flash_init3<4>(st);
    f32x16 negm;
#pragma unroll
    for (int r = 0; r < 16; ++r) negm[r] = 0.f;
    const int vb = lane_vbase(lane);
    const unsigned kaddr0 = lds0 + A_KRING + map * 8192 + hi * 1024 + r32 * 16, vaddr0 = lds0 + A_VRING + vb;
    asm volatile("" : "+v"(qf[0]), "+v"(qf[1]), "+v"(qf[2]), "+v"(qf[3]));
    asm volatile("s_waitcnt vmcnt(0)" ::: "memory");
    asm volatile("s_barrier" ::: "memory");
    int slot = 0;
    for (int t = 0; t < NTl; ++t) {
        const int s2 = (slot >= 1) ? slot - 1 : 2;
        if (t + 2 < NTl) DIFF_DMA(t + 2, s2);
        if (64 * t <= wrow0 + 31) {
            f32x16 p0 = negm, p1 = negm;
            qk_tile2(p0, p1, kaddr0 + slot * A_SLOT, qf);
            if (64 * t + 63 > wrow0) {
                const int kb = 64 * t + 4 * hi;
#pragma unroll
                for (int r = 0; r < 16; ++r) { const int kv = kb + (r & 3) + 8 * (r >> 2); if (kv > qrow) p0[r] = -INFINITY; if (kv + 32 > qrow) p1[r] = -INFINITY; }
            }
            if (flash_update3<4>(st, p0, p1, vaddr0 + slot * A_SLOT)) {
#pragma unroll
                for (int r = 0; r < 16; ++r) negm[r] = -st.m; }
        }
        if (t + 2 < NTl) { A_WAIT_BAR(4); } else { A_WAIT_BAR(0); }
        slot = (slot == 2) ? 0 : slot + 1;
    }
#undef DIFF_DMA
    const float lt = st.l + __shfl_xor(st.l, 32), il = 1.f / lt;
    LAS float* stage = (LAS float*)lds + wl * 4096 + r32;
    if (map == 1) {
#pragma unroll
        for (int db = 0; db < 4; ++db)
#pragma unroll
            for (int r = 0; r < 16; ++r) stage[(32 * db + crow(r, hi)) * 32] = st.o[db][r] * il;
    }
    asm volatile("s_waitcnt lgkmcnt(0)\n\ts_barrier" ::: "memory");
    if (map == 0) {
        float ss = 0.f;
#pragma unroll
        for (int db = 0; db < 4; ++db)
#pragma unroll
            for (int r = 0; r < 16; ++r) { const float v = st.o[db][r] * il - lam * stage[(32 * db + crow(r, hi)) * 32]; st.o[db][r] = v; ss += v * v; }
        ss += __shfl_xor(ss, 32);
        const float rs = rsqrtf(ss * (1.f / 128.f) + EPS) * (1.f - lam_init);
        bf16* Y = (bf16*)(ws + OFF_ZC) + (size_t)(b * 4096 + qrow) * 512 + hc * 128;
        bf16* Yd = dry ? (bf16*)(ws + OFF_SELM) + (tid * 128) : Y;
#pragma unroll
        for (int db = 0; db < 4; ++db)
#pragma unroll
            for (int rq = 0; rq < 4; ++rq) { const int d = 32 * db + 8 * rq + 4 * hi; bf16* yp = Y + d; bf16* yo = Yd + d; const u32x2 z = *(const u32x2*)yp; const f32x4 g = *(const f32x4*)(subg + d);
                const float z0 = __uint_as_float(z.x << 16), z1 = __uint_as_float(z.x & 0xffff0000u), z2 = __uint_as_float(z.y << 16), z3 = __uint_as_float(z.y & 0xffff0000u);
                u32x2 o; o.x = pk2(st.o[db][4 * rq] * rs * g[0] * z0, st.o[db][4 * rq + 1] * rs * g[1] * z1); o.y = pk2(st.o[db][4 * rq + 2] * rs * g[2] * z2, st.o[db][4 * rq + 3] * rs * g[3] * z3);
                *(u32x2*)yo = o; }
    }
    asm volatile("s_waitcnt lgkmcnt(0)\n\ts_barrier" ::: "memory");
}

constexpr int N_IMP = A_MISC, N_SELM = N_IMP + 64 * 65 * 4, N_UMASK = N_SELM + 512, N_SEQC = N_UMASK + 16, N_SEQD = N_SEQC + 80, N_CNT = N_SEQD + 16;
template <int MODE> __device__ __forceinline__ void nsa_ring(FlashSt<2>& st, unsigned char* lds, const char* Kg, const char* Vg, unsigned kdst, unsigned vdst, int n, int seqoff,
                                                             const bf16x8 (&qf)[4], int tb, int qloc, unsigned selLo, unsigned selHi, int r32, int hi, int vb) {
    const lds_cptr L = (lds_cptr)lds;
    const LAS unsigned char* seq = (const LAS unsigned char*)(L + seqoff);
    const unsigned lds0r = (unsigned)(uintptr_t)lds;
#define NSA_DMA(j, slot) do { glds16(Kg + (size_t)(j) * 8192, kdst + (slot) * A_SLOT); glds16(Vg + (size_t)(j) * 8192, vdst + (slot) * A_SLOT); } while (0)
    asm volatile("s_waitcnt vmcnt(0)" ::: "memory");
    { const int j0 = __builtin_amdgcn_readfirstlane((int)seq[0]); NSA_DMA(j0, 0); if (n > 1) { const int j1 = __builtin_amdgcn_readfirstlane((int)seq[1]); NSA_DMA(j1, 1); } }
    A_WAIT_BAR(0);
    int slot = 0;
    f32x16 negm;
#pragma unroll
    for (int r = 0; r < 16; ++r) negm[r] = 0.f;
    for (int i = 0; i < n; ++i) {
        const int s2 = (slot >= 1) ? slot - 1 : 2;
        if (i + 2 < n) { const int j2 = __builtin_amdgcn_readfirstlane((int)seq[i + 2]); NSA_DMA(j2, s2); }
        const int j = __builtin_amdgcn_readfirstlane((int)seq[i]);
        f32x16 p0 = negm, p1 = negm;
        qk_tile2(p0, p1, lds0r + A_KRING + hi * 1024 + r32 * 16 + slot * A_SLOT, qf);
        if (j == tb) {
#pragma unroll
            for (int r = 0; r < 16; ++r) { const int kv = 4 * hi + (r & 3) + 8 * (r >> 2); if (kv > qloc) p0[r] = -INFINITY; if (kv + 32 > qloc) p1[r] = -INFINITY; }
        } else if (MODE == 0) {
            const bool sel = (((j < 32) ? (selLo >> j) : (selHi >> (j - 32))) & 1u) != 0u;
            if (!sel) {
#pragma unroll
                for (int r = 0; r < 16; ++r) { p0[r] = -INFINITY; p1[r] = -INFINITY; } }
        } else if (j == tb - 8) {
#pragma unroll
            for (int r = 0; r < 16; ++r) { const int kv = 4 * hi + (r & 3) + 8 * (r >> 2); if (kv <= qloc) p0[r] = -INFINITY; if (kv + 32 <= qloc) p1[r] = -INFINITY; }
        }
        if (flash_update3<2>(st, p0, p1, lds0r + A_VRING + vb + slot * A_SLOT)) {
#pragma unroll
            for (int r = 0; r < 16; ++r) negm[r] = -st.m; }
        if (i + 2 < n) { A_WAIT_BAR(2); } else { A_WAIT_BAR(0); }
        slot = (slot == 2) ? 0 : slot + 1;
    }
#undef NSA_DMA
}
__device__ __forceinline__ void nsa_unit(unsigned char* lds, unsigned char* ws, int bg, int tb, bool dry = false) {
    int tid_o = threadIdx.x; asm volatile("" : "+v"(tid_o));
    const int tid = tid_o, lane = tid & 63, wid = __builtin_amdgcn_readfirstlane(tid >> 6), r32 = lane & 31, hi = lane >> 5;
    const unsigned lds0 = (unsigned)(uintptr_t)lds;
    const lds_cptr L = (lds_cptr)lds;
    const int b = bg >> 1, g = bg & 1, h = 4 * g + (wid >> 1), qloc = 32 * (wid & 1) + r32, t = 64 * tb + qloc, row = b * 4096 + t;
    const unsigned kdst = (unsigned)__builtin_amdgcn_readfirstlane(lds0 + A_KRING + wid * 1024), vdst = (unsigned)__builtin_amdgcn_readfirstlane(lds0 + A_VRING + wid * 1024);
    const int vb = lane_vbase(lane);
    LAS float* imp = (LAS float*)(L + N_IMP);
    LAS unsigned* selm = (LAS unsigned*)(L + N_SELM);
    LAS unsigned* umask = (LAS unsigned*)(L + N_UMASK);
    const int nvmax = 4 * tb + 3, nct = (nvmax + 63) >> 6;
    for (int i = tid; i < 64 * 65; i += 512) imp[i] = 0.f;
    if (tid < 128) selm[tid] = 0u;
    if (tid < 2) umask[tid] = 0u;
    asm volatile("s_waitcnt vmcnt(0)" ::: "memory");
    { const char* Kc = (const char*)(ws + OFF_KCMP) + (size_t)bg * 32768 + wid * 1024 + lane * 16; const char* Vc = (const char*)(ws + OFF_VCMP) + (size_t)bg * 32768 + wid * 1024 + lane * 16;
      for (int ct = 0; ct < nct; ++ct) { glds16(Kc + ct * 8192, kdst + ct * 8192); glds16(Vc + ct * 8192, vdst + ct * 8192); } }
    bf16x8 qf[4];
    const bf16* Qp = (const bf16*)(ws + OFF_QB) + ((size_t)(b * 8 + h) * 4096 + t) * 64 + 8 * hi;
#pragma unroll
    for (int d0 = 0; d0 < 4; ++d0) qf[d0] = *(const bf16x8*)(Qp + 16 * d0);
    const float* gt = (const float*)(ws + OFF_GATES) + (size_t)row * 24 + (h & 7) * 3;
    float g0 = gt[0], g1 = gt[1], g2 = gt[2];
    asm volatile("" : "+v"(qf[0]), "+v"(qf[1]), "+v"(qf[2]), "+v"(qf[3]), "+v"(g0), "+v"(g1), "+v"(g2));
    A_WAIT_BAR(0);
    const int nv = (t >= 31) ? ((t - 31) >> 4) + 1 : 0;
    f32x16 y[2];
    {
        float m = -1e30f, l = 0.f;
        for (int ct = 0; ct < nct; ++ct) {
            f32x16 p0, p1;
#pragma unroll
            for (int r = 0; r < 16; ++r) { p0[r] = 0.f; p1[r] = 0.f; }
            qk_tile2(p0, p1, lds0 + A_KRING + hi * 1024 + r32 * 16 + ct * 8192, qf);
            const int cb = 64 * ct + 4 * hi;
#pragma unroll
            for (int r = 0; r < 16; ++r) { const int c = cb + (r & 3) + 8 * (r >> 2); if (c >= nv) p0[r] = -INFINITY; if (c + 32 >= nv) p1[r] = -INFINITY; }
            const float rm = rowmax32(p0, p1), mn = fmaxf(m, rm);
            float ls = 0.f;
#pragma unroll
            for (int r = 0; r < 16; ++r) ls += __builtin_amdgcn_exp2f(p0[r] - mn) + __builtin_amdgcn_exp2f(p1[r] - mn);
            l = l * __builtin_amdgcn_exp2f(m - mn) + ls; m = mn;
        }
        const float lt = l + __shfl_xor(l, 32), il = lt > 0.f ? 1.f / lt : 0.f;
        f32x16 oc[2];
#pragma unroll
        for (int r = 0; r < 16; ++r) { oc[0][r] = 0.f; oc[1][r] = 0.f; }
        for (int ct = 0; ct < nct; ++ct) {
            f32x16 p0, p1;
#pragma unroll
            for (int r = 0; r < 16; ++r) { p0[r] = 0.f; p1[r] = 0.f; }
            qk_tile2(p0, p1, lds0 + A_KRING + hi * 1024 + r32 * 16 + ct * 8192, qf);
            const int cb = 64 * ct + 4 * hi;
#pragma unroll
            for (int r = 0; r < 16; ++r) { const int c = cb + (r & 3) + 8 * (r >> 2);
                p0[r] = (c >= nv) ? 0.f : __builtin_amdgcn_exp2f(p0[r] - m) * il; p1[r] = (c + 32 >= nv) ? 0.f : __builtin_amdgcn_exp2f(p1[r] - m) * il; }
            LAS float* ir = imp + qloc * 65 + 16 * ct + hi;
#pragma unroll
            for (int rq = 0; rq < 4; ++rq) {
                const float q0 = (p0[4 * rq] + p0[4 * rq + 1]) + (p0[4 * rq + 2] + p0[4 * rq + 3]), q1 = (p1[4 * rq] + p1[4 * rq + 1]) + (p1[4 * rq + 2] + p1[4 * rq + 3]);
                __hip_atomic_fetch_add(ir + 2 * rq, q0, __ATOMIC_RELAXED, __HIP_MEMORY_SCOPE_WORKGROUP);
                __hip_atomic_fetch_add(ir + 2 * rq + 1, p0[4 * rq + 3], __ATOMIC_RELAXED, __HIP_MEMORY_SCOPE_WORKGROUP);
                __hip_atomic_fetch_add(ir + 8 + 2 * rq, q1, __ATOMIC_RELAXED, __HIP_MEMORY_SCOPE_WORKGROUP);
                if (16 * ct + 8 + 2 * rq + hi + 1 < 64) __hip_atomic_fetch_add(ir + 8 + 2 * rq + 1, p1[4 * rq + 3], __ATOMIC_RELAXED, __HIP_MEMORY_SCOPE_WORKGROUP);
            }
            pv_only2(oc, lds0 + A_VRING + vb + ct * 8192, p0, p1);
        }
#pragma unroll
        for (int r = 0; r < 16; ++r) { y[0][r] = g0 * oc[0][r]; y[1][r] = g0 * oc[1][r]; }
    }
    asm volatile("s_waitcnt lgkmcnt(0)\n\ts_barrier" ::: "memory");
    {
        const int q = tid >> 3, part = tid & 7;
        float sc[8];
#pragma unroll
        for (int i = 0; i < 8; ++i) { const int j = 8 * part + i; const bool forced = (j == 0) || (j == tb) || (j == tb - 1);
            sc[i] = forced ? 1e30f : (j <= tb ? imp[q * 65 + j] : -1e30f); }
#pragma unroll
        for (int i = 0; i < 8; ++i) imp[q * 65 + 8 * part + i] = sc[i];
        asm volatile("s_waitcnt lgkmcnt(0)\n\ts_barrier" ::: "memory");
        int rank[8];
#pragma unroll
        for (int i = 0; i < 8; ++i) rank[i] = 0;
        for (int k = 0; k < 64; ++k) { const float sk = imp[q * 65 + k];
#pragma unroll
            for (int i = 0; i < 8; ++i) rank[i] += (sk > sc[i] || (sk == sc[i] && k < 8 * part + i)) ? 1 : 0; }
        unsigned bits = 0u;
#pragma unroll
        for (int i = 0; i < 8; ++i) bits |= (rank[i] < 16) ? (1u << i) : 0u;
        bits <<= 8 * (part & 3);
        __hip_atomic_fetch_or(selm + q * 2 + (part >> 2), bits, __ATOMIC_RELAXED, __HIP_MEMORY_SCOPE_WORKGROUP);
        __hip_atomic_fetch_or(umask + (part >> 2), bits, __ATOMIC_RELAXED, __HIP_MEMORY_SCOPE_WORKGROUP);
        asm volatile("s_waitcnt lgkmcnt(0)\n\ts_barrier" ::: "memory");
        if (tid == 0) {
            LAS unsigned char* sq = (LAS unsigned char*)(L + N_SEQC); LAS unsigned char* sd = (LAS unsigned char*)(L + N_SEQD); LAS int* cnt = (LAS int*)(L + N_CNT);
            const unsigned long long um = ((unsigned long long)umask[1] << 32) | umask[0];
            int n = 0; sq[n++] = (unsigned char)tb;
            for (int j = 0; j < tb; ++j) if ((um >> j) & 1ull) sq[n++] = (unsigned char)j;
            cnt[0] = n;
            int n2 = 0; sd[n2++] = (unsigned char)tb;
            for (int j = (tb >= 8 ? tb - 8 : 0); j < tb; ++j) sd[n2++] = (unsigned char)j;
            cnt[1] = n2;
        }
        asm volatile("s_waitcnt lgkmcnt(0)\n\ts_barrier" ::: "memory");
    }
    const unsigned selLo = selm[qloc * 2], selHi = selm[qloc * 2 + 1];
    const int nC = __builtin_amdgcn_readfirstlane(((const LAS int*)(L + N_CNT))[0]), nD = __builtin_amdgcn_readfirstlane(((const LAS int*)(L + N_CNT))[1]);
    { const float* cs = (const float*)(ws + OFF_COS) + (size_t)row * 32 + 4 * hi; const float* sn = (const float*)(ws + OFF_SIN) + (size_t)row * 32 + 4 * hi;
#pragma unroll
      for (int d0 = 0; d0 < 4; ++d0) { const f32x4 c = *(const f32x4*)(cs + 8 * d0), s = *(const f32x4*)(sn + 8 * d0); u32x4 w = __builtin_bit_cast(u32x4, qf[d0]); u32x4 o;
#pragma unroll
          for (int e = 0; e < 4; ++e) { const float x1 = __uint_as_float(w[e] << 16), x2 = __uint_as_float(w[e] & 0xffff0000u); o[e] = pk2(x1 * c[e] - x2 * s[e], x2 * c[e] + x1 * s[e]); }
          qf[d0] = __builtin_bit_cast(bf16x8, o); } }
    asm volatile("" : "+v"(qf[0]), "+v"(qf[1]), "+v"(qf[2]), "+v"(qf[3]));
    {
        FlashSt<2> st; flash_init3<2>(st);
        const char* Kg = (const char*)(ws + OFF_KSEL) + (size_t)bg * 524288 + wid * 1024 + lane * 16; const char* Vg = (const char*)(ws + OFF_VSEL) + (size_t)bg * 524288 + wid * 1024 + lane * 16;
        nsa_ring<0>(st, lds, Kg, Vg, kdst, vdst, nC, N_SEQC, qf, tb, qloc, selLo, selHi, r32, hi, vb);
        const float lt = st.l + __shfl_xor(st.l, 32), sc = g1 / lt;
#pragma unroll
        for (int r = 0; r < 16; ++r) { y[0][r] += sc * st.o[0][r]; y[1][r] += sc * st.o[1][r]; }
    }
    {
        FlashSt<2> st; flash_init3<2>(st);
        const char* Kg = (const char*)(ws + OFF_KWIN) + (size_t)bg * 524288 + wid * 1024 + lane * 16; const char* Vg = (const char*)(ws + OFF_VWIN) + (size_t)bg * 524288 + wid * 1024 + lane * 16;
        nsa_ring<1>(st, lds, Kg, Vg, kdst, vdst, nD, N_SEQD, qf, tb, qloc, selLo, selHi, r32, hi, vb);
        const float lt = st.l + __shfl_xor(st.l, 32), sc = g2 / lt;
#pragma unroll
        for (int r = 0; r < 16; ++r) { y[0][r] += sc * st.o[0][r]; y[1][r] += sc * st.o[1][r]; }
    }
    bf16* Y = (bf16*)(ws + OFF_ZB) + (size_t)row * 512 + h * 64;
    bf16* Yd = dry ? (bf16*)(ws + OFF_SELM) + (tid * 64) : Y;
#pragma unroll
    for (int db = 0; db < 2; ++db)
#pragma unroll
        for (int rq = 0; rq < 4; ++rq) { bf16* yp = Y + 32 * db + 8 * rq + 4 * hi; bf16* yo = Yd + 32 * db + 8 * rq + 4 * hi; const u32x2 z = *(const u32x2*)yp;
            const float z0 = __uint_as_float(z.x << 16), z1 = __uint_as_float(z.x & 0xffff0000u), z2 = __uint_as_float(z.y << 16), z3 = __uint_as_float(z.y & 0xffff0000u);
            u32x2 o; o.x = pk2(y[db][4 * rq] * z0, y[db][4 * rq + 1] * z1); o.y = pk2(y[db][4 * rq + 2] * z2, y[db][4 * rq + 3] * z3);
            *(u32x2*)yo = o; }
}

__device__ __forceinline__ void compress_unit(unsigned char* lds, unsigned char* ws, int kv, int bg, int rc) {
    int tid_o = threadIdx.x; asm volatile("" : "+v"(tid_o));
    const int tid = tid_o, lane = tid & 63, wid = __builtin_amdgcn_readfirstlane(tid >> 6), r32 = lane & 31, hi = lane >> 5;
    const int c = 32 * rc + r32;
    const int cl = c < 255 ? c : 254;
    const bf16* Ap = (const bf16*)(ws + (kv ? OFF_VCB : OFF_KCB)) + ((size_t)bg * 4096 + 16 * cl) * 64 + 8 * hi;
    const bf16* Bp = (const bf16*)(ws + OFF_CW1) + (size_t)(kv * 256 + 32 * wid + r32) * 2048 + 8 * hi;
    f32x16 acc;
#pragma unroll
    for (int r = 0; r < 16; ++r) acc[r] = 0.f;
#pragma unroll 8
    for (int k = 0; k < 2048; k += 16) {
        const bf16x8 a = *(const bf16x8*)(Ap + k), w = *(const bf16x8*)(Bp + k);
        acc = __builtin_amdgcn_mfma_f32_32x32x16_bf16(w, a, acc, 0, 0, 0);
    }
    const float* cb = (const float*)(ws + OFF_CB1) + kv * 256 + 32 * wid + 4 * hi;
    bf16x8 hf[2];
    { float hv[16];
#pragma unroll
      for (int rq = 0; rq < 4; ++rq) { const f32x4 bb = *(const f32x4*)(cb + 8 * rq);
#pragma unroll
          for (int e = 0; e < 4; ++e) hv[4 * rq + e] = siluf_(acc[4 * rq + e] + bb[e]); }
      u32x4 w0, w1;
      w0.x = pk2(hv[0], hv[1]); w0.y = pk2(hv[2], hv[3]); w0.z = pk2(hv[4], hv[5]); w0.w = pk2(hv[6], hv[7]);
      w1.x = pk2(hv[8], hv[9]); w1.y = pk2(hv[10], hv[11]); w1.z = pk2(hv[12], hv[13]); w1.w = pk2(hv[14], hv[15]);
      hf[0] = __builtin_bit_cast(bf16x8, w0); hf[1] = __builtin_bit_cast(bf16x8, w1); }
    const bf16* W2 = (const bf16*)(ws + OFF_CW2) + (size_t)kv * 64 * 256 + 32 * wid + 4 * hi;
    f32x16 po[2];
#pragma unroll
    for (int dbk = 0; dbk < 2; ++dbk) {
#pragma unroll
        for (int r = 0; r < 16; ++r) po[dbk][r] = 0.f;
#pragma unroll
        for (int s = 0; s < 2; ++s) {
            const bf16* wr = W2 + (size_t)(32 * dbk + r32) * 256 + 16 * s;
            const u32x2 lo = *(const u32x2*)wr, hh = *(const u32x2*)(wr + 8);
            u32x4 wv; wv.x = lo.x; wv.y = lo.y; wv.z = hh.x; wv.w = hh.y;
            po[dbk] = __builtin_amdgcn_mfma_f32_32x32x16_bf16(__builtin_bit_cast(bf16x8, wv), hf[s], po[dbk], 0, 0, 0);
        }
    }
    LAS float* part = (LAS float*)lds;
    __syncthreads();
#pragma unroll
    for (int dbk = 0; dbk < 2; ++dbk)
#pragma unroll
        for (int r = 0; r < 16; ++r) part[(wid * 64 + 32 * dbk + crow(r, hi)) * 32 + r32] = po[dbk][r];
    __syncthreads();
    {
        const int row = tid & 31, d4 = tid >> 5, cc = 32 * rc + row;
        float o[4];
#pragma unroll
        for (int e = 0; e < 4; ++e) { float sum = 0.f;
#pragma unroll
            for (int w = 0; w < 8; ++w) sum += part[(w * 64 + 4 * d4 + e) * 32 + row];
            o[e] = (cc < 255) ? sum : 0.f; }
        bf16* dst = (bf16*)(ws + (kv ? OFF_VCMP : OFF_KCMP)) + (size_t)bg * 16384 + (kv ? vtile_off(cc, 4 * d4) : ktile_off(cc, 4 * d4));
        store_bf<4>(dst, o);
    }
    __syncthreads();
}
__device__ __forceinline__ void cumsum_unit(unsigned char* lds, unsigned char* ws, int bh) {
    int tid_o = threadIdx.x; asm volatile("" : "+v"(tid_o));
    const int tid = tid_o, lane = tid & 63, wid = tid >> 6, b = bh >> 3, h = bh & 7;
    const float* lf = (const float*)(ws + OFF_LOGF) + ((size_t)(b * 4096 + 8 * tid)) * 8 + h;
    float v[8]; float s = 0.f;
#pragma unroll
    for (int i = 0; i < 8; ++i) { s += lf[i * 8]; v[i] = s; }
    float incl = s;
#pragma unroll
    for (int of = 1; of < 64; of <<= 1) { const float t = __shfl_up(incl, of); if (lane >= of) incl += t; }
    LAS float* wsum = (LAS float*)lds;
    __syncthreads();
    if (lane == 63) wsum[wid] = incl;
    __syncthreads();
    float base = incl - s;
    for (int w = 0; w < wid; ++w) base += wsum[w];
    float* cf = (float*)(ws + OFF_CF) + (size_t)bh * 4096 + 8 * tid;
    f32x4 o0 = {-(base + v[0]), -(base + v[1]), -(base + v[2]), -(base + v[3])}, o1 = {-(base + v[4]), -(base + v[5]), -(base + v[6]), -(base + v[7])};
    *(f32x4*)cf = o0; *(f32x4*)(cf + 4) = o1;
    __syncthreads();
}

constexpr size_t OFF_BAR = OFF_CTL + 131072;
constexpr int LDS_BARST = 131072 + 64;
#define XB_TMO      128
#define XB_XCNT(j)  (256  + 64 * (j))
#define XB_XSUB(j)  (1280 + 64 * (j))
#define XB_XGEN(j)  (2304 + 64 * (j))
#define XB_TOP      3328
#define XB_TOPGEN   3392
#define XCD_BAR_WORDS 3456
#define XB_SPIN_CAP (1u << 18)

__device__ __forceinline__ unsigned xb_ld(unsigned* p)              { return __hip_atomic_load(p, __ATOMIC_RELAXED, __HIP_MEMORY_SCOPE_AGENT); }
__device__ __forceinline__ unsigned xb_add(unsigned* p, unsigned v) { return __hip_atomic_fetch_add(p, v, __ATOMIC_RELAXED, __HIP_MEMORY_SCOPE_AGENT); }
__device__ __forceinline__ unsigned xb_xcc_id() { return (unsigned)__builtin_amdgcn_s_getreg((3 << 11) | 20) & 0xFu; }
#define XB_SPIN(cond, bar) do { unsigned _sp = 0; while (cond) { __builtin_amdgcn_s_sleep(1); \
    if ((++_sp & 255u) == 0u) { if (xb_ld(&(bar)[XB_TMO])) break; if (_sp > XB_SPIN_CAP) { atomicAdd(&(bar)[XB_TMO], 1u); break; } } } } while (0)

struct XcdBarrier {
    unsigned* bar; unsigned x;
    volatile LAS unsigned* st;
};

__device__ __forceinline__ XcdBarrier xcd_barrier_post(unsigned* bar, volatile LAS unsigned* st) {
    XcdBarrier b; b.bar = bar; b.x = xb_xcc_id(); b.st = st;
    if (threadIdx.x == 0) (void)xb_add(&bar[XB_XCNT(b.x)], 1u);
    return b;
}
__device__ __forceinline__ void xcd_barrier_complete(unsigned* bar, unsigned x, unsigned& nloc, unsigned& nx) {
    const unsigned G = gridDim.x * gridDim.y * gridDim.z;
    unsigned sum, cnt, mine, sp = 0u;
    for (;;) {
        sum = 0u; cnt = 0u; mine = 0u;
#pragma unroll
        for (unsigned j = 0; j < 16; ++j) { const unsigned c = xb_ld(&bar[XB_XCNT(j)]); sum += c; cnt += (c > 0u) ? 1u : 0u; mine = (j == x) ? c : mine; }
        if (sum == G) break;
        __builtin_amdgcn_s_sleep(1);
        if ((++sp & 255u) == 0u) { if (xb_ld(&bar[XB_TMO])) break; if (sp > XB_SPIN_CAP) { atomicAdd(&bar[XB_TMO], 1u); break; } }
    }
    nloc = mine > 0u ? mine : 1u; nx = cnt > 0u ? cnt : 1u;
}

__device__ __forceinline__ void xcd_barrier(const XcdBarrier& b) {
    asm volatile("s_waitcnt vmcnt(0)" ::: "memory");
    __syncthreads();
    if (threadIdx.x == 0) {
        unsigned* bar = b.bar;
        __builtin_amdgcn_s_waitcnt(0);
        unsigned nloc = b.st[0], nx = b.st[1];
        if (nloc == 0u) { xcd_barrier_complete(bar, b.x, nloc, nx); b.st[0] = nloc; b.st[1] = nx; }
        const unsigned old = xb_add(&bar[XB_XSUB(b.x)], 1u);
        const unsigned gen = old / nloc;
        if (old + 1u == (gen + 1u) * nloc) {
            __builtin_amdgcn_fence(__ATOMIC_RELEASE, "agent");
            asm volatile("s_waitcnt vmcnt(0)" ::: "memory");
            const unsigned og = xb_add(&bar[XB_TOP], 1u);
            const unsigned tg = og / nx;
            if (og + 1u == (tg + 1u) * nx) xb_add(&bar[XB_TOPGEN], 1u);
            else XB_SPIN(xb_ld(&bar[XB_TOPGEN]) == tg, bar);
            __builtin_amdgcn_fence(__ATOMIC_ACQUIRE, "agent");
            xb_add(&bar[XB_XGEN(b.x)], 1u);
            asm volatile("s_waitcnt vmcnt(0)" ::: "memory");
        } else {
            XB_SPIN(xb_ld(&bar[XB_XGEN(b.x)]) == gen, bar);
            __builtin_amdgcn_fence(__ATOMIC_ACQUIRE, "agent");
            asm volatile("s_waitcnt vmcnt(0)" ::: "memory");
        }
    }
    __syncthreads();
}

struct KArgs;
__device__ __forceinline__ void conv_tile(bool active, float (*tile)[65], int vt, const float* src, int ld, int K, bf16* dst, const float* kscale, int mode, int bx, int by) {
    const int n0 = bx * 64, k0 = by * 64, tx = vt & 63, ty = vt >> 6;
    const int n = n0 + tx;
    const int sc = mode == 0 ? n : mode == 1 ? win_srccol(n) : (n & ~63) + ((n & 1) << 5) + ((n & 63) >> 1);
    if (active) {
        float v[16];
#pragma unroll
        for (int i = 0; i < 16; ++i) v[i] = (sc >= 0) ? src[(size_t)(k0 + 4 * i + ty) * ld + sc] : 0.f;
        if (kscale) {
#pragma unroll
            for (int i = 0; i < 16; ++i) v[i] *= kscale[k0 + 4 * i + ty]; }
#pragma unroll
        for (int i = 0; i < 16; ++i) tile[tx][4 * i + ty] = v[i];
    }
    __syncthreads();
    if (active) {
#pragma unroll
        for (int p = 0; p < 2; ++p) { const int it = vt + 256 * p, r = it >> 3, c = it & 7; const float* t = &tile[r][8 * c];
            u32x4 o; o.x = pk2(t[0], t[1]); o.y = pk2(t[2], t[3]); o.z = pk2(t[4], t[5]); o.w = pk2(t[6], t[7]);
            *(u32x4*)(dst + (size_t)(n0 + r) * K + k0 + 8 * c) = o; }
    }
    __syncthreads();
}
namespace cg = cooperative_groups;
constexpr int NT = 512;
constexpr int LDS_BYTES = 147456;
struct KArgs { const void* in[23]; float* out; unsigned char* ws; };

#define OPAQUE_TID() int tid = threadIdx.x; asm volatile("" : "+v"(tid))
#define VRUN(VT, NVB, CALL) do { OPAQUE_TID(); constexpr int per_ = NT / (VT); for (int vb = blockIdx.x * per_ + tid / (VT); vb < (NVB); vb += gridDim.x * per_) { const int vt = tid % (VT); CALL; } } while (0)
#define VRUN_BAR(NVB, CALL) do { OPAQUE_TID(); float (*tile)[65] = (float (*)[65])(lds + (tid >> 8) * 64 * 65 * 4); (void)tile; const int nvb_ = (NVB); for (int it_ = 0; it_ * (int)gridDim.x * 2 < nvb_; ++it_) { const int vb = (it_ * (int)gridDim.x + (int)blockIdx.x) * 2 + (tid >> 8); const int vt = tid & 255; const bool active = vb < nvb_; CALL; } } while (0)

#ifndef FAST_FOX
#define FAST_FOX 1
#endif
#ifndef FAST_DIFF
#define FAST_DIFF 1
#endif
#ifndef FAST_NSA
#define FAST_NSA 1
#endif
#ifndef REP_U
#define REP_U 0
#endif
#ifndef REP_SYNC
#define REP_SYNC 0
#endif
#ifndef REP_SUMSQ
#define REP_SUMSQ 0
#endif
#ifndef REP_P0
#define REP_P0 0
#endif
#ifndef REP_PRO
#define REP_PRO 0
#endif
#ifndef REP_INPROJ
#define REP_INPROJ 0
#endif
#ifndef REP_P2
#define REP_P2 0
#endif
#ifndef REP_FOX
#define REP_FOX 0
#endif
#ifndef REP_DIFF
#define REP_DIFF 0
#endif
#ifndef REP_NSA
#define REP_NSA 0
#endif
#ifndef REP_GATEBR
#define REP_GATEBR 0
#endif
#ifndef REP_OUT
#define REP_OUT 0
#endif
#ifndef FAST_P2
#define FAST_P2 1
#endif
#ifndef DO_ALL
#define DO_ALL 1
#endif
#ifndef DO_PRO
#define DO_PRO DO_ALL
#endif
#ifndef DO_INPROJ
#define DO_INPROJ DO_ALL
#endif
#ifndef DO_P2
#define DO_P2 DO_ALL
#endif
#ifndef DO_ATTN
#define DO_ATTN DO_ALL
#endif
#ifndef DO_GATEBR
#define DO_GATEBR DO_ALL
#endif
#ifndef DO_OUT
#define DO_OUT DO_ALL
#endif
#ifndef DO_PLE
#define DO_PLE DO_ALL
#endif
#ifndef DO_TAIL
#define DO_TAIL DO_ALL
#endif
__global__ void __launch_bounds__(NT) __attribute__((amdgpu_waves_per_eu(2, 2))) mega(KArgs a) {
    extern __shared__ __attribute__((aligned(16))) unsigned char lds[];
    cg::grid_group grid = cg::this_grid();
    { volatile LAS unsigned* st0 = (volatile LAS unsigned*)((LAS unsigned char*)lds + LDS_BARST); if (threadIdx.x < 2) st0[threadIdx.x] = 0u; }
    __syncthreads();
    const XcdBarrier xbar = xcd_barrier_post((unsigned*)(a.ws + OFF_BAR), (volatile LAS unsigned*)((LAS unsigned char*)lds + LDS_BARST));
#define GSYNC() xcd_barrier(xbar)
    unsigned char* ws = a.ws; float* X = a.out;
    const float* x = (const float*)a.in[0]; const float* p = (const float*)a.in[1]; const int* pos = (const int*)a.in[2];
    const float *norm_g = (const float*)a.in[3], *w_in = (const float*)a.in[4], *b_forget = (const float*)a.in[5];
    const float *pe_k = (const float*)a.in[6], *w1_k = (const float*)a.in[7], *b1_k = (const float*)a.in[8], *w2_k = (const float*)a.in[9];
    const float *pe_v = (const float*)a.in[10], *w1_v = (const float*)a.in[11], *b1_v = (const float*)a.in[12], *w2_v = (const float*)a.in[13];
    const float *diff_lam = (const float*)a.in[14], *subln = (const float*)a.in[15];
    const float *w_out = (const float*)a.in[19], *w_ple = (const float*)a.in[20], *w_pg = (const float*)a.in[21], *final_g = (const float*)a.in[22];
#if DO_PRO
    for (int rep0_ = 0; rep0_ <= REP_P0; ++rep0_) {
    VRUN(256, M / 4, d_xprep(vb, vt, x, ws));
    VRUN(256, M * 32 / 256, d_rope_table(vb, vt, pos, ws));
    VRUN(256, (2 * M * 256 / 4) / 256, d_pconv(vb, vt, p, ws));
    for (int l = 0; l < DEPTH; ++l) {
        { OPAQUE_TID(); if (blockIdx.x == 0 && tid < 64) d_lam(tid, diff_lam + l * 256, ws, l); }
    }
    }
#endif
    for (int l = 0; l < DEPTH; ++l) {
        const float* wl = w_in + (size_t)l * 1024 * NIN; const float* ng = norm_g + l * 1024;
#if DO_PRO
        for (int rep_ = 0; rep_ <= REP_PRO; ++rep_) {
        { OPAQUE_TID(); float (*tile)[65] = (float (*)[65])(lds + (tid >> 8) * 64 * 65 * 4);
          const int njobs = 2952 + (l == 0 ? 1152 : 0);
          for (int it_ = 0; it_ * (int)gridDim.x * 2 < njobs; ++it_) {
              int j = (it_ * (int)gridDim.x + (int)blockIdx.x) * 2 + (tid >> 8); const bool active = j < njobs;
              const float* src = wl; int ld = NIN, K = 1024, mode = 1, bx = 0, by = 0; bf16* dst = (bf16*)(ws + OFF_WIN); const float* ks = ng;
              if (j < 1536) { bx = j % 96; by = j / 96; }
              else if (j < 2304) { j -= 1536; bx = j % 48; by = j / 48; src = wl + 5920; mode = 0; dst = (bf16*)(ws + OFF_WMG); }
              else if (j < 2688) { j -= 2304; const int i = j >> 7, r = j & 127; bx = r & 15; by = r >> 4; src = (const float*)a.in[16 + i] + (size_t)l * 512 * 1024; ld = 1024; K = 512; mode = 0; dst = (bf16*)(ws + OFF_WBR) + (size_t)i * 1024 * 512; ks = nullptr; }
              else if (j < 2944) { j -= 2688; const int kv = j >> 7, r = j & 127; bx = r & 3; by = r >> 2; src = (kv ? w1_v : w1_k) + (size_t)l * 2048 * 256; ld = 256; K = 2048; mode = 0; dst = (bf16*)(ws + OFF_CW1) + (size_t)kv * 256 * 2048; ks = nullptr; }
              else if (j < 2952) { j -= 2944; const int kv = j >> 2; by = j & 3; src = (kv ? w2_v : w2_k) + (size_t)l * 256 * 64; ld = 64; K = 256; mode = kv ? 0 : 2; dst = (bf16*)(ws + OFF_CW2) + (size_t)kv * 64 * 256; ks = nullptr; }
              else { j -= 2952; const int ll = j / 576, r = j % 576; ld = 1024; mode = 0; ks = nullptr;
                  if (r < 256) { bx = r & 15; by = r >> 4; src = w_out + (size_t)ll * 1024 * 1024; dst = (bf16*)(ws + OFF_WOUT) + (size_t)ll * 1024 * 1024; }
                  else if (r < 512) { const int r2 = r - 256; bx = r2 & 15; by = r2 >> 4; src = w_pg + (size_t)ll * 1024 * 1024; dst = (bf16*)(ws + OFF_WPG) + (size_t)ll * 1024 * 1024; }
                  else { const int r2 = r - 512; bx = r2 & 15; by = r2 >> 4; src = w_ple + (size_t)ll * 256 * 1024; K = 256; dst = (bf16*)(ws + OFF_WPL) + (size_t)ll * 1024 * 256; } }
              conv_tile(active, tile, tid & 255, src, ld, K, dst, ks, mode, bx, by);
          } }
        { OPAQUE_TID(); if (blockIdx.x >= 64 && blockIdx.x < 96 && tid < 256) d_cb1_part(blockIdx.x - 64, tid, pe_k + l * 2048, w1_k + (size_t)l * 2048 * 256, pe_v + l * 2048, w1_v + (size_t)l * 2048 * 256, ws); }
        }
#endif
        if (l == 0) grid.sync(); else GSYNC();
        EpiCtx E{ws, b_forget + l * 8, l == 0 ? x : X, X, 0};
#if DO_INPROJ
        { OPAQUE_TID(); if (blockIdx.x == 0) d_cb1_sum(tid, b1_k + l * 256, b1_v + l * 256, ws); }
        for (int rep_ = 0; rep_ <= REP_INPROJ; ++rep_) { FAST_GEMM(EPI_INPROJ, ws + OFF_XB, ws + OFF_WIN, NP, 1024, true); }
#endif
        GSYNC();
#if DO_P2
        for (int rep_ = 0; rep_ <= REP_P2; ++rep_) {
#if FAST_P2
        for (int u = blockIdx.x; u < 160; u += gridDim.x) { if (u < 128) compress_unit(lds, ws, u >> 6, (u >> 3) & 7, u & 7); else cumsum_unit(lds, ws, u - 128); }
#else
        VRUN(64, 32, d_cumsum(vb, vt, ws));
        VRUN_BAR(256 * 8 * 2, d_compress(active, vb, vt, (float*)lds + (tid >> 8) * 256, ws));
#endif
        }
#endif
        GSYNC();
#if DO_ATTN
#if FAST_FOX
        for (int rep_ = (REP_FOX ? 1 : 0); rep_ >= 0; --rep_) for (int u = blockIdx.x; u < 512; u += gridDim.x) fox_unit(lds, ws, u & 31, u < 256 ? 15 - (u >> 5) : (u >> 5) - 8, rep_ > 0 ? REP_FOX : 0);
        __syncthreads();
#else
        VRUN(64, 32 * 64, d_fox(vb, vt, ws));
#endif
#if FAST_DIFF
        { const float lam = ((const float*)(ws + OFF_CTL))[CTL_LAM + l], lam_init = 0.8f - 0.6f * expf(-0.3f * (float)l);
          for (int rep_ = REP_DIFF; rep_ >= 0; --rep_) for (int u = blockIdx.x; u < 512; u += gridDim.x) diff_unit(lds, ws, u & 15, u < 256 ? 31 - (u >> 4) : (u >> 4) - 16, subln + l * 128, lam, lam_init, rep_ > 0); }
#else
        { OPAQUE_TID(); if ((tid >> 6) < 4) { for (int vb = blockIdx.x * 4 + (tid >> 6); vb < 16 * 64; vb += gridDim.x * 4) d_diff(vb, tid & 63, (float (*)[129])(lds + (tid >> 6) * 64 * 129 * 4), ws, subln + l * 128, l); } }
#endif
#if FAST_NSA
        __syncthreads();
        for (int rep_ = REP_NSA; rep_ >= 0; --rep_) for (int u = blockIdx.x; u < 512; u += gridDim.x) nsa_unit(lds, ws, u & 7, u < 256 ? 63 - (u >> 3) : (u >> 3) - 32, rep_ > 0);
#else
        __syncthreads();
        VRUN(64, 8 * 64, d_nsa_topk(vb, vt, (float (*)[65])(lds + (tid >> 6) * 64 * 65 * 4), ws));
        GSYNC();
        VRUN(64, 32 * 64, d_nsa_attn(vb, vt, (float (*)[65])(lds + (tid >> 6) * 64 * 65 * 4), ws));
#endif
#endif
        GSYNC();
#if DO_GATEBR
        for (int rep_ = 0; rep_ <= REP_GATEBR; ++rep_) {
        FAST_GEMM(EPI_GATE, (const bf16*)(ws + OFF_XB), (const bf16*)(ws + OFF_WMG), 1024, 1024, false);
        FAST_GEMM(EPI_BR0, (const bf16*)(ws + OFF_ZA), (const bf16*)(ws + OFF_WBR), 1024, 512, false);
        FAST_GEMM(EPI_GATE, (const bf16*)(ws + OFF_XB), (const bf16*)(ws + OFF_WMG) + (size_t)1024 * 1024, 1024, 1024, false);
        FAST_GEMM(EPI_BR1, (const bf16*)(ws + OFF_ZB), (const bf16*)(ws + OFF_WBR) + (size_t)1024 * 512, 1024, 512, false);
        FAST_GEMM(EPI_GATE, (const bf16*)(ws + OFF_XB), (const bf16*)(ws + OFF_WMG) + (size_t)2 * 1024 * 1024, 1024, 1024, false);
        FAST_GEMM(EPI_BR2, (const bf16*)(ws + OFF_ZC), (const bf16*)(ws + OFF_WBR) + (size_t)2 * 1024 * 512, 1024, 512, false);
        }
#endif
        GSYNC();
#if DO_OUT
        for (int rep_ = 0; rep_ <= (l == 0 ? REP_OUT : 0); ++rep_) FAST_GEMM(EPI_OUT, (const bf16*)(ws + OFF_MERGED), (const bf16*)(ws + OFF_WOUT) + (size_t)l * 1024 * 1024, 1024, 1024, false);
#endif
        GSYNC();
#if DO_PLE
        for (int rep_ = 0; rep_ <= REP_U; ++rep_) FAST_GEMM(EPI_U, (const bf16*)(ws + OFF_PB) + (size_t)l * M * 256, (const bf16*)(ws + OFF_WPL) + (size_t)l * 1024 * 256, 1024, 256, false);
        FAST_GEMM(EPI_PLE, (const bf16*)(ws + OFF_X1B), (const bf16*)(ws + OFF_WPG) + (size_t)l * 1024 * 1024, 1024, 1024, false);
#endif
        GSYNC();
#if DO_TAIL
        for (int rep_ = 0; rep_ < 10 * REP_SYNC; ++rep_) GSYNC();
        for (int rep_ = 0; rep_ <= REP_SUMSQ; ++rep_) { if (l + 1 < DEPTH) VRUN(256, M / 4, d_sumsq(vb, vt, X, ws)); }
#endif
    }
#if DO_TAIL
    VRUN(256, M / 4, d_final(vb, vt, X, final_g));
#endif
}

extern "C" void kernel_launch(void* const* d_in, const int* in_sizes, int n_in, void* d_out, int out_size, void* d_ws, size_t ws_size, hipStream_t stream) {
    static int grid_blocks = 0;
    if (grid_blocks == 0) {
        if (n_in != 23 || ws_size < WS_NEED || out_size != M * DM) { fprintf(stderr, "kernel_launch: unexpected sizes (n_in %d ws %zu out %d)\n", n_in, ws_size, out_size); grid_blocks = -1; return; }
        int dev = 0, cus = 0, per_cu = 0;
        (void)hipGetDevice(&dev); (void)hipDeviceGetAttribute(&cus, hipDeviceAttributeMultiprocessorCount, dev);
        (void)hipFuncSetAttribute((const void*)mega, hipFuncAttributeMaxDynamicSharedMemorySize, LDS_BYTES);
        (void)hipOccupancyMaxActiveBlocksPerMultiprocessor(&per_cu, (const void*)mega, NT, LDS_BYTES);
        if (per_cu < 1) { fprintf(stderr, "kernel_launch: occupancy query says %d blocks per CU\n", per_cu); grid_blocks = -1; return; }
        grid_blocks = cus * 1;
    }
    if (grid_blocks < 0) return;
    (void)hipMemsetAsync((char*)d_ws + OFF_CTL, 0, 262144, stream);
    KArgs a{};
    for (int i = 0; i < 23; ++i) a.in[i] = d_in[i];
    a.out = (float*)d_out; a.ws = (unsigned char*)d_ws;
    void* args[] = {&a};
    hipError_t e = hipLaunchCooperativeKernel((const void*)mega, dim3(grid_blocks), dim3(NT), args, LDS_BYTES, stream);
    if (e != hipSuccess) fprintf(stderr, "cooperative launch failed: %s (grid %d)\n", hipGetErrorString(e), grid_blocks);
}
```

Before: 2.531 ms.

## Chain gate/branch GEMMs per tile, store intermediates in bf16, LDS-stage compressor

Replaces six separate gate and branch GEMM phases with two chained phases. Each block keeps the same output tile across the three branches and accumulates the gated sum through a bf16 scratch buffer. Branch, U and T intermediates move from f32 to bf16, row rstd is hoisted per tile, and the compressor MLP now stages its A operand into LDS with a re-tiled weight layout. It also switches bf16 packing to hardware conversion, drops the waves_per_eu attribute, and hard-requires 256 CUs. In exchange it adds extra rounding of intermediates and depends on the device having exactly 256 CUs.

Result: faster. 2.352 ms (-7.1%).

```diff
diff --git a/kernel.hip b/kernel.hip
--- a/kernel.hip
+++ b/kernel.hip
@@ -25,12 +25,12 @@
 constexpr size_t OFF_QA = 139 * MiB, OFF_KA = 155 * MiB, OFF_VA = 171 * MiB, OFF_QB = 187 * MiB, OFF_QC = 203 * MiB, OFF_KC = 219 * MiB, OFF_VC = 235 * MiB;
 constexpr size_t OFF_KCB = 251 * MiB, OFF_VCB = 255 * MiB, OFF_KSEL = 259 * MiB, OFF_KWIN = 263 * MiB, OFF_VSEL = 267 * MiB, OFF_VWIN = 271 * MiB;
 constexpr size_t WS_NEED = 275 * MiB;
-constexpr size_t OFF_G = 139 * MiB, OFF_MERGED = 171 * MiB, OFF_T = 203 * MiB, OFF_X1B = 203 * MiB, OFF_U = 139 * MiB;
+constexpr size_t OFF_G = 139 * MiB  , OFF_T = 235 * MiB  , OFF_MERGED = OFF_T, OFF_X1B = 203 * MiB, OFF_U = 139 * MiB;
 constexpr int CTL_LAM = 64;
 
 __device__ __forceinline__ bf16 f2bf(float f) { unsigned u = __float_as_uint(f); return (bf16)((u + 0x7fffu + ((u >> 16) & 1u)) >> 16); }
 __device__ __forceinline__ float bf2f(bf16 h) { return __uint_as_float(((unsigned)h) << 16); }
-__device__ __forceinline__ unsigned pk2(float lo, float hi) { return (unsigned)f2bf(lo) | ((unsigned)f2bf(hi) << 16); }
+__device__ __forceinline__ unsigned pk2(float lo, float hi) { typedef float f2_ __attribute__((ext_vector_type(2))); typedef __bf16 b2_ __attribute__((ext_vector_type(2))); f2_ v = {lo, hi}; b2_ b = __builtin_convertvector(v, b2_); return __builtin_bit_cast(unsigned, b); }
 __device__ __forceinline__ float sigmoidf_(float x) { return 1.f / (1.f + __expf(-x)); }
 __device__ __forceinline__ float siluf_(float x) { return x / (1.f + __expf(-x)); }
 __device__ __forceinline__ float logsigmoidf_(float x) { return x >= 0.f ? -log1pf(expf(-x)) : x - log1pf(expf(x)); }
@@ -66,7 +66,7 @@
     return -1;
 }
 
-enum { EPI_INPROJ = 0, EPI_GATE = 1, EPI_BR0 = 2, EPI_BR1 = 3, EPI_BR2 = 4, EPI_OUT = 5, EPI_U = 6, EPI_PLE = 7 };
+enum { EPI_INPROJ = 0, EPI_GATE = 1, EPI_BR0 = 2, EPI_BR1 = 3, EPI_BR2 = 4, EPI_OUT = 5, EPI_U = 6, EPI_PLE = 7, EPI_GATE3 = 9, EPI_BR3 = 10 };
 struct EpiCtx { unsigned char* ws; const float* bfg; const float* xin; float* X; int gi; };
 
 __device__ __forceinline__ float row_rstd(const unsigned char* ws, int row) {
@@ -88,25 +88,34 @@
 template <int KIND, int T> __device__ __forceinline__ void pre_load(const EpiCtx& E, int row, int col, Pre& p) {
     unsigned char* ws = E.ws; const size_t idx = (size_t)row * 1024 + col;
     if constexpr (KIND == EPI_INPROJ) {
-        p.rs = row_rstd(ws, row);
         if constexpr (T == T_KROPE || T == T_QC || T == T_KC) { const int d = col & 63;
             const f32x4 c = *(const f32x4*)((const float*)(ws + OFF_COS) + (size_t)row * 32 + (d >> 1)), s = *(const f32x4*)((const float*)(ws + OFF_SIN) + (size_t)row * 32 + (d >> 1));
 #pragma unroll
             for (int i = 0; i < 4; ++i) { p.a[i] = c[i]; p.b[i] = s[i]; } }
-    } else if constexpr (KIND == EPI_GATE) { p.rs = row_rstd(ws, row);
+    } else if constexpr (KIND == EPI_GATE || KIND == EPI_GATE3) {
+    } else if constexpr (KIND == EPI_BR3) {
+        const u32x4 g = *(const u32x4*)((const bf16*)(ws + OFF_G) + (size_t)E.gi * M * 1024 + idx);
+#pragma unroll
+        for (int i = 0; i < 4; ++i) { p.a[2 * i] = __uint_as_float(g[i] << 16); p.a[2 * i + 1] = __uint_as_float(g[i] & 0xffff0000u); }
+        if (E.gi > 0) { const u32x4 t = *(const u32x4*)((const bf16*)(ws + OFF_T) + idx);
+#pragma unroll
+            for (int i = 0; i < 4; ++i) { p.b[2 * i] = __uint_as_float(t[i] << 16); p.b[2 * i + 1] = __uint_as_float(t[i] & 0xffff0000u); } }
+        else {
+#pragma unroll
+            for (int i = 0; i < 8; ++i) p.b[i] = 0.f; }
     } else if constexpr (KIND == EPI_BR0 || KIND == EPI_BR1 || KIND == EPI_BR2) {
         const u32x4 g = *(const u32x4*)((const bf16*)(ws + OFF_G) + idx);
 #pragma unroll
         for (int i = 0; i < 4; ++i) { p.a[2 * i] = __uint_as_float(g[i] << 16); p.a[2 * i + 1] = __uint_as_float(g[i] & 0xffff0000u); }
-        if constexpr (KIND != EPI_BR0) { const float* T_ = (const float*)(ws + OFF_T) + idx; const f32x4 t0 = *(const f32x4*)T_, t1 = *(const f32x4*)(T_ + 4);
-#pragma unroll
-            for (int i = 0; i < 4; ++i) { p.b[i] = t0[i]; p.b[4 + i] = t1[i]; } }
+        if constexpr (KIND != EPI_BR0) { const u32x4 t = *(const u32x4*)((const bf16*)(ws + OFF_T) + idx);
+#pragma unroll
+            for (int i = 0; i < 4; ++i) { p.b[2 * i] = __uint_as_float(t[i] << 16); p.b[2 * i + 1] = __uint_as_float(t[i] & 0xffff0000u); } }
     } else if constexpr (KIND == EPI_OUT) { const f32x4 t0 = *(const f32x4*)(E.xin + idx), t1 = *(const f32x4*)(E.xin + idx + 4);
 #pragma unroll
         for (int i = 0; i < 4; ++i) { p.a[i] = t0[i]; p.a[4 + i] = t1[i]; }
-    } else if constexpr (KIND == EPI_PLE) { const f32x4 t0 = *(const f32x4*)(E.X + idx), t1 = *(const f32x4*)(E.X + idx + 4); const float* U = (const float*)(ws + OFF_U) + idx; const f32x4 u0 = *(const f32x4*)U, u1 = *(const f32x4*)(U + 4);
-#pragma unroll
-        for (int i = 0; i < 4; ++i) { p.a[i] = t0[i]; p.a[4 + i] = t1[i]; p.b[i] = u0[i]; p.b[4 + i] = u1[i]; }
+    } else if constexpr (KIND == EPI_PLE) { const f32x4 t0 = *(const f32x4*)(E.X + idx), t1 = *(const f32x4*)(E.X + idx + 4); const u32x4 u = *(const u32x4*)((const bf16*)(ws + OFF_U) + idx);
+#pragma unroll
+        for (int i = 0; i < 4; ++i) { p.a[i] = t0[i]; p.a[4 + i] = t1[i]; p.b[2 * i] = __uint_as_float(u[i] << 16); p.b[2 * i + 1] = __uint_as_float(u[i] & 0xffff0000u); }
     }
 }
 __device__ __forceinline__ void st_f32x8(float* dst, const float* v) { f32x4 a = {v[0], v[1], v[2], v[3]}, b = {v[4], v[5], v[6], v[7]}; *(f32x4*)dst = a; *(f32x4*)(dst + 4) = b; }
@@ -161,6 +170,14 @@
                 for (int i = 0; i < W; ++i) o[i] = sigmoidf_(v[i]);
             }
         }
+    } else if constexpr (KIND == EPI_GATE3) {
+#pragma unroll
+        for (int i = 0; i < W; ++i) v[i] = sigmoidf_(a[i] * p.rs);
+        store_bf<W>((bf16*)(ws + OFF_G) + (size_t)E.gi * M * 1024 + idx, v);
+    } else if constexpr (KIND == EPI_BR3) {
+#pragma unroll
+        for (int i = 0; i < W; ++i) v[i] = p.a[i] * a[i] + p.b[i];
+        store_bf<W>((bf16*)(ws + OFF_T) + idx, v);
     } else if constexpr (KIND == EPI_GATE) {
 #pragma unroll
         for (int i = 0; i < W; ++i) v[i] = sigmoidf_(a[i] * p.rs);
@@ -169,14 +186,14 @@
 #pragma unroll
         for (int i = 0; i < W; ++i) { v[i] = p.a[i] * a[i]; if (KIND != EPI_BR0) v[i] += p.b[i]; }
         if constexpr (KIND == EPI_BR2) store_bf<W>((bf16*)(ws + OFF_MERGED) + idx, v);
-        else st_f32x8((float*)(ws + OFF_T) + idx, v);
+        else store_bf<W>((bf16*)(ws + OFF_T) + idx, v);
     } else if constexpr (KIND == EPI_OUT) {
 #pragma unroll
         for (int i = 0; i < W; ++i) v[i] = p.a[i] + a[i];
         st_f32x8(E.X + idx, v);
         store_bf<W>((bf16*)(ws + OFF_X1B) + idx, v);
     } else if constexpr (KIND == EPI_U) {
-        st_f32x8((float*)(ws + OFF_U) + idx, a);
+        store_bf<W>((bf16*)(ws + OFF_U) + idx, a);
     } else if constexpr (KIND == EPI_PLE) {
 #pragma unroll
         for (int i = 0; i < W; ++i) v[i] = p.a[i] + sigmoidf_(a[i]) * p.b[i];
@@ -185,24 +202,6 @@
     }
 }
 
-template <int MODE> __device__ __forceinline__ void d_convT(bool active, int bx, int by, int vt, float (*tile)[65], const float* src, int ld, int K, bf16* dst, const float* kscale) {
-    const int n0 = bx * 64, k0 = by * 64, tx = vt & 63, ty = vt >> 6;
-    const int n = n0 + tx;
-    int sc;
-    if (MODE == 0) sc = n; else if (MODE == 1) sc = win_srccol(n); else sc = (n & ~63) + ((n & 1) << 5) + ((n & 63) >> 1);
-    if (active) {
-#pragma unroll 4
-        for (int i = 0; i < 16; ++i) { const int kk = 4 * i + ty; float v = 0.f; if (sc >= 0) { v = src[(size_t)(k0 + kk) * ld + sc]; if (kscale) v *= kscale[k0 + kk]; } tile[tx][kk] = v; }
-    }
-    __syncthreads();
-    if (active) {
-#pragma unroll
-        for (int p = 0; p < 2; ++p) { const int it = vt + 256 * p, r = it >> 3, c = it & 7; const float* t = &tile[r][8 * c];
-            u32x4 o; o.x = pk2(t[0], t[1]); o.y = pk2(t[2], t[3]); o.z = pk2(t[4], t[5]); o.w = pk2(t[6], t[7]);
-            *(u32x4*)(dst + (size_t)(n0 + r) * K + k0 + 8 * c) = o; }
-    }
-    __syncthreads();
-}
 __device__ __forceinline__ void d_xprep(int vb, int vt, const float* x, unsigned char* ws) {
     const int row = vb * 4 + (vt >> 6), lane = vt & 63;
     const f32x4* xr = (const f32x4*)(x + (size_t)row * 1024) + lane; float ss = 0.f;
@@ -592,9 +591,21 @@
 template <int KIND> struct EpiFast {
     static constexpr bool PERM = true, AFTER_DRAIN = false;
     EpiCtx E;
-    template <int T, int AI, int MH> __device__ __forceinline__ void grp(const pg8::f32x4 (&acc)[2][2][4][2], int row0, int col0) const {
+    template <int T, int AI, int MH> __device__ __forceinline__ void grp(const pg8::f32x4 (&acc)[2][2][4][2], int row0, int col0, const float (&rs)[2][4]) const {
         Pre p00, p01, p10, p11;
+        p00.rs = p01.rs = rs[AI][2 * MH]; p10.rs = p11.rs = rs[AI][2 * MH + 1];
         const int r0 = row0 + AI * 128 + (2 * MH) * 16, r1 = r0 + 16;
+        if constexpr (KIND == EPI_PLE) {
+            pre_load<KIND, T>(E, r0, col0, p00); pre_load<KIND, T>(E, r0, col0 + 128, p01);
+            { const pg8::f32x4 v0 = acc[AI][0][2 * MH][0], v1 = acc[AI][0][2 * MH][1]; float v[8] = {v0[0], v0[1], v0[2], v0[3], v1[0], v1[1], v1[2], v1[3]}; emit_fin<KIND, T>(E, r0, col0, v, p00); }
+            { const pg8::f32x4 v0 = acc[AI][1][2 * MH][0], v1 = acc[AI][1][2 * MH][1]; float v[8] = {v0[0], v0[1], v0[2], v0[3], v1[0], v1[1], v1[2], v1[3]}; emit_fin<KIND, T>(E, r0, col0 + 128, v, p01); }
+            asm volatile("" ::: "memory");
+            pre_load<KIND, T>(E, r1, col0, p10); pre_load<KIND, T>(E, r1, col0 + 128, p11);
+            { const pg8::f32x4 v0 = acc[AI][0][2 * MH + 1][0], v1 = acc[AI][0][2 * MH + 1][1]; float v[8] = {v0[0], v0[1], v0[2], v0[3], v1[0], v1[1], v1[2], v1[3]}; emit_fin<KIND, T>(E, r1, col0, v, p10); }
+            { const pg8::f32x4 v0 = acc[AI][1][2 * MH + 1][0], v1 = acc[AI][1][2 * MH + 1][1]; float v[8] = {v0[0], v0[1], v0[2], v0[3], v1[0], v1[1], v1[2], v1[3]}; emit_fin<KIND, T>(E, r1, col0 + 128, v, p11); }
+            asm volatile("" ::: "memory");
+            return;
+        }
         pre_load<KIND, T>(E, r0, col0, p00); pre_load<KIND, T>(E, r0, col0 + 128, p01); pre_load<KIND, T>(E, r1, col0, p10); pre_load<KIND, T>(E, r1, col0 + 128, p11);
         { const pg8::f32x4 v0 = acc[AI][0][2 * MH][0], v1 = acc[AI][0][2 * MH][1]; float v[8] = {v0[0], v0[1], v0[2], v0[3], v1[0], v1[1], v1[2], v1[3]}; emit_fin<KIND, T>(E, r0, col0, v, p00); }
         { const pg8::f32x4 v0 = acc[AI][1][2 * MH][0], v1 = acc[AI][1][2 * MH][1]; float v[8] = {v0[0], v0[1], v0[2], v0[3], v1[0], v1[1], v1[2], v1[3]}; emit_fin<KIND, T>(E, r0, col0 + 128, v, p01); }
@@ -603,7 +614,18 @@
         asm volatile("" ::: "memory");
     }
     template <int T> __device__ __forceinline__ void run(const pg8::f32x4 (&acc)[2][2][4][2], int row0, int col0) const {
-        grp<T, 0, 0>(acc, row0, col0); grp<T, 0, 1>(acc, row0, col0); grp<T, 1, 0>(acc, row0, col0); grp<T, 1, 1>(acc, row0, col0);
+        float rs[2][4];
+        if constexpr (KIND == EPI_INPROJ || KIND == EPI_GATE || KIND == EPI_GATE3) {
+#pragma unroll
+            for (int ai = 0; ai < 2; ++ai)
+#pragma unroll
+                for (int m = 0; m < 4; ++m) rs[ai][m] = row_rstd(E.ws, row0 + ai * 128 + m * 16);
+        } else {
+#pragma unroll
+            for (int ai = 0; ai < 2; ++ai)
+#pragma unroll
+                for (int m = 0; m < 4; ++m) rs[ai][m] = 1.f; }
+        grp<T, 0, 0>(acc, row0, col0, rs); grp<T, 0, 1>(acc, row0, col0, rs); grp<T, 1, 0>(acc, row0, col0, rs); grp<T, 1, 1>(acc, row0, col0, rs);
     }
     __device__ __forceinline__ void operator()(const pg8::f32x4 (&acc)[2][2][4][2], const pg8::Unit& u, int wr, int wc, int fr, int fq) const {
         const int row0 = u.pm * 256 + wr * 64 + fr, col0 = u.pn * 256 + wc * 32 + 8 * fq;
@@ -624,8 +646,18 @@
                 case T_ZC: run<T_ZC>(acc, row0, col0); break;
                 default: run<T_SPECIAL>(acc, row0, col0); break;
             }
+        } else if constexpr (KIND == EPI_GATE3 || KIND == EPI_BR3) {
+            EpiFast<KIND> t = *this; t.E.gi = u.pn >> 2;
+            t.template run<0>(acc, (u.pm & 63) * 256 + wr * 64 + fr, (u.pn & 3) * 256 + wc * 32 + 8 * fq);
         } else run<0>(acc, row0, col0);
     }
+};
+struct ChainOrder {
+    int pm, pn4, rowmul;
+    __device__ __forceinline__ void init(int G, int c, int rowmul_) { pg8::StaticOrder S0; S0.init(M, 1024, G, c); pg8::Unit u0; S0.next(0, u0); pm = u0.pm; pn4 = u0.pn; rowmul = rowmul_; }
+    __device__ __forceinline__ bool next(int i, pg8::Unit& u) const { if (i >= 3) return false; u.pm = pm + 64 * i * rowmul; u.pn = 4 * i + pn4; return true; }
+    __device__ __forceinline__ void a_ready(const pg8::Unit&) const {}
+    __device__ __forceinline__ void done(const pg8::Unit&) const {}
 };
 #define FAST_GEMM(KIND, Aptr, Bptr, N_, K_, ALIGN) do { pg8::Gemm g_{(const pg8::bf16_t*)(Aptr), (const pg8::bf16_t*)(Bptr), M, (N_), (K_)}; pg8::StaticOrder S_; S_.init(M, (N_), (int)gridDim.x, (int)blockIdx.x); \
         EpiFast<KIND> Ep_{E}; pg8::gemm_phase<EpiFast<KIND>, pg8::StaticOrder, ALIGN, true>((PG8_LAS unsigned char*)lds, g_, S_, Ep_); } while (0)
@@ -1130,17 +1162,26 @@
 __device__ __forceinline__ void compress_unit(unsigned char* lds, unsigned char* ws, int kv, int bg, int rc) {
     int tid_o = threadIdx.x; asm volatile("" : "+v"(tid_o));
     const int tid = tid_o, lane = tid & 63, wid = __builtin_amdgcn_readfirstlane(tid >> 6), r32 = lane & 31, hi = lane >> 5;
-    const int c = 32 * rc + r32;
-    const int cl = c < 255 ? c : 254;
-    const bf16* Ap = (const bf16*)(ws + (kv ? OFF_VCB : OFF_KCB)) + ((size_t)bg * 4096 + 16 * cl) * 64 + 8 * hi;
-    const bf16* Bp = (const bf16*)(ws + OFF_CW1) + (size_t)(kv * 256 + 32 * wid + r32) * 2048 + 8 * hi;
+    const unsigned lds0 = (unsigned)(uintptr_t)lds;
+    { const char* Ab = (const char*)(ws + (kv ? OFF_VCB : OFF_KCB)) + ((size_t)bg * 4096 + 512 * rc) * 128;
+      asm volatile("s_waitcnt vmcnt(0)" ::: "memory");
+#pragma unroll
+      for (int i = 0; i < 9; ++i) { const int q = (i * 8 + wid) * 64 + lane, blk = q / 129, qq = q - blk * 129; const int sg = blk * 128 + (qq < 128 ? qq : 127);
+          glds16(Ab + (size_t)sg * 16, (unsigned)__builtin_amdgcn_readfirstlane(lds0 + (i * 8 + wid) * 1024)); }
+      asm volatile("s_waitcnt vmcnt(0)\n\ts_barrier" ::: "memory"); }
+    const bf16* Bp = (const bf16*)(ws + OFF_CW1) + (size_t)kv * 256 * 2048 + ((size_t)wid * 128 * 64 + lane) * 8;
+    const lds_cptr Al = (lds_cptr)lds + 2064 * r32 + 16 * hi;
     f32x16 acc;
 #pragma unroll
     for (int r = 0; r < 16; ++r) acc[r] = 0.f;
 #pragma unroll 8
-    for (int k = 0; k < 2048; k += 16) {
-        const bf16x8 a = *(const bf16x8*)(Ap + k), w = *(const bf16x8*)(Bp + k);
-        acc = __builtin_amdgcn_mfma_f32_32x32x16_bf16(w, a, acc, 0, 0, 0);
+    for (int l = 0; l < 32; ++l) {
+        const lds_cptr ap = Al + l * 128 + (l >> 4) * 16;
+#pragma unroll
+        for (int q = 0; q < 4; ++q) {
+            const bf16x8 a = *(const LAS bf16x8*)(ap + q * 32), w = *(const bf16x8*)(Bp + (size_t)(4 * l + q) * 512);
+            acc = __builtin_amdgcn_mfma_f32_32x32x16_bf16(w, a, acc, 0, 0, 0);
+        }
     }
     const float* cb = (const float*)(ws + OFF_CB1) + kv * 256 + 32 * wid + 4 * hi;
     bf16x8 hf[2];
@@ -1283,7 +1324,7 @@
 __device__ __forceinline__ void conv_tile(bool active, float (*tile)[65], int vt, const float* src, int ld, int K, bf16* dst, const float* kscale, int mode, int bx, int by) {
     const int n0 = bx * 64, k0 = by * 64, tx = vt & 63, ty = vt >> 6;
     const int n = n0 + tx;
-    const int sc = mode == 0 ? n : mode == 1 ? win_srccol(n) : (n & ~63) + ((n & 1) << 5) + ((n & 63) >> 1);
+    const int sc = (mode == 0 || mode == 3) ? n : mode == 1 ? win_srccol(n) : (n & ~63) + ((n & 1) << 5) + ((n & 63) >> 1);
     if (active) {
         float v[16];
 #pragma unroll
@@ -1299,7 +1340,9 @@
 #pragma unroll
         for (int p = 0; p < 2; ++p) { const int it = vt + 256 * p, r = it >> 3, c = it & 7; const float* t = &tile[r][8 * c];
             u32x4 o; o.x = pk2(t[0], t[1]); o.y = pk2(t[2], t[3]); o.z = pk2(t[4], t[5]); o.w = pk2(t[6], t[7]);
-            *(u32x4*)(dst + (size_t)(n0 + r) * K + k0 + 8 * c) = o; }
+            const int nn = n0 + r, kk = k0 + 8 * c;
+            if (mode == 3) *(u32x4*)(dst + ((size_t)((nn >> 5) * (K >> 4) + (kk >> 4)) * 64 + (nn & 31) + 32 * ((kk & 15) >> 3)) * 8) = o;
+            else *(u32x4*)(dst + (size_t)nn * K + kk) = o; }
     }
     __syncthreads();
 }
@@ -1387,7 +1430,7 @@
 #ifndef DO_TAIL
 #define DO_TAIL DO_ALL
 #endif
-__global__ void __launch_bounds__(NT) __attribute__((amdgpu_waves_per_eu(2, 2))) mega(KArgs a) {
+__global__ void __launch_bounds__(NT) mega(KArgs a) {
     extern __shared__ __attribute__((aligned(16))) unsigned char lds[];
     cg::grid_group grid = cg::this_grid();
     { volatile LAS unsigned* st0 = (volatile LAS unsigned*)((LAS unsigned char*)lds + LDS_BARST); if (threadIdx.x < 2) st0[threadIdx.x] = 0u; }
@@ -1395,24 +1438,40 @@
     const XcdBarrier xbar = xcd_barrier_post((unsigned*)(a.ws + OFF_BAR), (volatile LAS unsigned*)((LAS unsigned char*)lds + LDS_BARST));
 #define GSYNC() xcd_barrier(xbar)
     unsigned char* ws = a.ws; float* X = a.out;
-    const float* x = (const float*)a.in[0]; const float* p = (const float*)a.in[1]; const int* pos = (const int*)a.in[2];
-    const float *norm_g = (const float*)a.in[3], *w_in = (const float*)a.in[4], *b_forget = (const float*)a.in[5];
-    const float *pe_k = (const float*)a.in[6], *w1_k = (const float*)a.in[7], *b1_k = (const float*)a.in[8], *w2_k = (const float*)a.in[9];
-    const float *pe_v = (const float*)a.in[10], *w1_v = (const float*)a.in[11], *b1_v = (const float*)a.in[12], *w2_v = (const float*)a.in[13];
-    const float *diff_lam = (const float*)a.in[14], *subln = (const float*)a.in[15];
-    const float *w_out = (const float*)a.in[19], *w_ple = (const float*)a.in[20], *w_pg = (const float*)a.in[21], *final_g = (const float*)a.in[22];
+    typedef const KArgs __attribute__((address_space(4)))* kargp_t;
+#define KIN(i) ([&]() { kargp_t kp_ = (kargp_t)__builtin_amdgcn_kernarg_segment_ptr(); asm volatile("" : "+s"(kp_)); return kp_->in[i]; }())
+#define I_x ((const float*)KIN(0))
+#define I_p ((const float*)KIN(1))
+#define I_pos ((const int*)KIN(2))
+#define I_norm_g ((const float*)KIN(3))
+#define I_w_in ((const float*)KIN(4))
+#define I_b_forget ((const float*)KIN(5))
+#define I_pe_k ((const float*)KIN(6))
+#define I_w1_k ((const float*)KIN(7))
+#define I_b1_k ((const float*)KIN(8))
+#define I_w2_k ((const float*)KIN(9))
+#define I_pe_v ((const float*)KIN(10))
+#define I_w1_v ((const float*)KIN(11))
+#define I_b1_v ((const float*)KIN(12))
+#define I_w2_v ((const float*)KIN(13))
+#define I_diff_lam ((const float*)KIN(14))
+#define I_subln ((const float*)KIN(15))
+#define I_w_out ((const float*)KIN(19))
+#define I_w_ple ((const float*)KIN(20))
+#define I_w_pg ((const float*)KIN(21))
+#define I_final_g ((const float*)KIN(22))
 #if DO_PRO
     for (int rep0_ = 0; rep0_ <= REP_P0; ++rep0_) {
-    VRUN(256, M / 4, d_xprep(vb, vt, x, ws));
-    VRUN(256, M * 32 / 256, d_rope_table(vb, vt, pos, ws));
-    VRUN(256, (2 * M * 256 / 4) / 256, d_pconv(vb, vt, p, ws));
+    VRUN(256, M / 4, d_xprep(vb, vt, I_x, ws));
+    VRUN(256, M * 32 / 256, d_rope_table(vb, vt, I_pos, ws));
+    VRUN(256, (2 * M * 256 / 4) / 256, d_pconv(vb, vt, I_p, ws));
     for (int l = 0; l < DEPTH; ++l) {
-        { OPAQUE_TID(); if (blockIdx.x == 0 && tid < 64) d_lam(tid, diff_lam + l * 256, ws, l); }
+        { OPAQUE_TID(); if (blockIdx.x == 0 && tid < 64) d_lam(tid, I_diff_lam + l * 256, ws, l); }
     }
     }
 #endif
     for (int l = 0; l < DEPTH; ++l) {
-        const float* wl = w_in + (size_t)l * 1024 * NIN; const float* ng = norm_g + l * 1024;
+        const float* wl = I_w_in + (size_t)l * 1024 * NIN; const float* ng = I_norm_g + l * 1024;
 #if DO_PRO
         for (int rep_ = 0; rep_ <= REP_PRO; ++rep_) {
         { OPAQUE_TID(); float (*tile)[65] = (float (*)[65])(lds + (tid >> 8) * 64 * 65 * 4);
@@ -1422,22 +1481,22 @@
               const float* src = wl; int ld = NIN, K = 1024, mode = 1, bx = 0, by = 0; bf16* dst = (bf16*)(ws + OFF_WIN); const float* ks = ng;
               if (j < 1536) { bx = j % 96; by = j / 96; }
               else if (j < 2304) { j -= 1536; bx = j % 48; by = j / 48; src = wl + 5920; mode = 0; dst = (bf16*)(ws + OFF_WMG); }
-              else if (j < 2688) { j -= 2304; const int i = j >> 7, r = j & 127; bx = r & 15; by = r >> 4; src = (const float*)a.in[16 + i] + (size_t)l * 512 * 1024; ld = 1024; K = 512; mode = 0; dst = (bf16*)(ws + OFF_WBR) + (size_t)i * 1024 * 512; ks = nullptr; }
-              else if (j < 2944) { j -= 2688; const int kv = j >> 7, r = j & 127; bx = r & 3; by = r >> 2; src = (kv ? w1_v : w1_k) + (size_t)l * 2048 * 256; ld = 256; K = 2048; mode = 0; dst = (bf16*)(ws + OFF_CW1) + (size_t)kv * 256 * 2048; ks = nullptr; }
-              else if (j < 2952) { j -= 2944; const int kv = j >> 2; by = j & 3; src = (kv ? w2_v : w2_k) + (size_t)l * 256 * 64; ld = 64; K = 256; mode = kv ? 0 : 2; dst = (bf16*)(ws + OFF_CW2) + (size_t)kv * 64 * 256; ks = nullptr; }
+              else if (j < 2688) { j -= 2304; const int i = j >> 7, r = j & 127; bx = r & 15; by = r >> 4; src = (const float*)KIN(16 + i) + (size_t)l * 512 * 1024; ld = 1024; K = 512; mode = 0; dst = (bf16*)(ws + OFF_WBR) + (size_t)i * 1024 * 512; ks = nullptr; }
+              else if (j < 2944) { j -= 2688; const int kv = j >> 7, r = j & 127; bx = r & 3; by = r >> 2; src = (kv ? I_w1_v : I_w1_k) + (size_t)l * 2048 * 256; ld = 256; K = 2048; mode = 3; dst = (bf16*)(ws + OFF_CW1) + (size_t)kv * 256 * 2048; ks = nullptr; }
+              else if (j < 2952) { j -= 2944; const int kv = j >> 2; by = j & 3; src = (kv ? I_w2_v : I_w2_k) + (size_t)l * 256 * 64; ld = 64; K = 256; mode = kv ? 0 : 2; dst = (bf16*)(ws + OFF_CW2) + (size_t)kv * 64 * 256; ks = nullptr; }
               else { j -= 2952; const int ll = j / 576, r = j % 576; ld = 1024; mode = 0; ks = nullptr;
-                  if (r < 256) { bx = r & 15; by = r >> 4; src = w_out + (size_t)ll * 1024 * 1024; dst = (bf16*)(ws + OFF_WOUT) + (size_t)ll * 1024 * 1024; }
-                  else if (r < 512) { const int r2 = r - 256; bx = r2 & 15; by = r2 >> 4; src = w_pg + (size_t)ll * 1024 * 1024; dst = (bf16*)(ws + OFF_WPG) + (size_t)ll * 1024 * 1024; }
-                  else { const int r2 = r - 512; bx = r2 & 15; by = r2 >> 4; src = w_ple + (size_t)ll * 256 * 1024; K = 256; dst = (bf16*)(ws + OFF_WPL) + (size_t)ll * 1024 * 256; } }
+                  if (r < 256) { bx = r & 15; by = r >> 4; src = I_w_out + (size_t)ll * 1024 * 1024; dst = (bf16*)(ws + OFF_WOUT) + (size_t)ll * 1024 * 1024; }
+                  else if (r < 512) { const int r2 = r - 256; bx = r2 & 15; by = r2 >> 4; src = I_w_pg + (size_t)ll * 1024 * 1024; dst = (bf16*)(ws + OFF_WPG) + (size_t)ll * 1024 * 1024; }
+                  else { const int r2 = r - 512; bx = r2 & 15; by = r2 >> 4; src = I_w_ple + (size_t)ll * 256 * 1024; K = 256; dst = (bf16*)(ws + OFF_WPL) + (size_t)ll * 1024 * 256; } }
               conv_tile(active, tile, tid & 255, src, ld, K, dst, ks, mode, bx, by);
           } }
-        { OPAQUE_TID(); if (blockIdx.x >= 64 && blockIdx.x < 96 && tid < 256) d_cb1_part(blockIdx.x - 64, tid, pe_k + l * 2048, w1_k + (size_t)l * 2048 * 256, pe_v + l * 2048, w1_v + (size_t)l * 2048 * 256, ws); }
+        { OPAQUE_TID(); if (blockIdx.x >= 64 && blockIdx.x < 96 && tid < 256) d_cb1_part(blockIdx.x - 64, tid, I_pe_k + l * 2048, I_w1_k + (size_t)l * 2048 * 256, I_pe_v + l * 2048, I_w1_v + (size_t)l * 2048 * 256, ws); }
         }
 #endif
         if (l == 0) grid.sync(); else GSYNC();
-        EpiCtx E{ws, b_forget + l * 8, l == 0 ? x : X, X, 0};
+        EpiCtx E{ws, I_b_forget + l * 8, l == 0 ? I_x : X, X, 0};
 #if DO_INPROJ
-        { OPAQUE_TID(); if (blockIdx.x == 0) d_cb1_sum(tid, b1_k + l * 256, b1_v + l * 256, ws); }
+        { OPAQUE_TID(); if (blockIdx.x == 0) d_cb1_sum(tid, I_b1_k + l * 256, I_b1_v + l * 256, ws); }
         for (int rep_ = 0; rep_ <= REP_INPROJ; ++rep_) { FAST_GEMM(EPI_INPROJ, ws + OFF_XB, ws + OFF_WIN, NP, 1024, true); }
 #endif
         GSYNC();
@@ -1461,9 +1520,9 @@
 #endif
 #if FAST_DIFF
         { const float lam = ((const float*)(ws + OFF_CTL))[CTL_LAM + l], lam_init = 0.8f - 0.6f * expf(-0.3f * (float)l);
-          for (int rep_ = REP_DIFF; rep_ >= 0; --rep_) for (int u = blockIdx.x; u < 512; u += gridDim.x) diff_unit(lds, ws, u & 15, u < 256 ? 31 - (u >> 4) : (u >> 4) - 16, subln + l * 128, lam, lam_init, rep_ > 0); }
+          for (int rep_ = REP_DIFF; rep_ >= 0; --rep_) for (int u = blockIdx.x; u < 512; u += gridDim.x) diff_unit(lds, ws, u & 15, u < 256 ? 31 - (u >> 4) : (u >> 4) - 16, I_subln + l * 128, lam, lam_init, rep_ > 0); }
 #else
-        { OPAQUE_TID(); if ((tid >> 6) < 4) { for (int vb = blockIdx.x * 4 + (tid >> 6); vb < 16 * 64; vb += gridDim.x * 4) d_diff(vb, tid & 63, (float (*)[129])(lds + (tid >> 6) * 64 * 129 * 4), ws, subln + l * 128, l); } }
+        { OPAQUE_TID(); if ((tid >> 6) < 4) { for (int vb = blockIdx.x * 4 + (tid >> 6); vb < 16 * 64; vb += gridDim.x * 4) d_diff(vb, tid & 63, (float (*)[129])(lds + (tid >> 6) * 64 * 129 * 4), ws, I_subln + l * 128, l); } }
 #endif
 #if FAST_NSA
         __syncthreads();
@@ -1478,12 +1537,10 @@
         GSYNC();
 #if DO_GATEBR
         for (int rep_ = 0; rep_ <= REP_GATEBR; ++rep_) {
-        FAST_GEMM(EPI_GATE, (const bf16*)(ws + OFF_XB), (const bf16*)(ws + OFF_WMG), 1024, 1024, false);
-        FAST_GEMM(EPI_BR0, (const bf16*)(ws + OFF_ZA), (const bf16*)(ws + OFF_WBR), 1024, 512, false);
-        FAST_GEMM(EPI_GATE, (const bf16*)(ws + OFF_XB), (const bf16*)(ws + OFF_WMG) + (size_t)1024 * 1024, 1024, 1024, false);
-        FAST_GEMM(EPI_BR1, (const bf16*)(ws + OFF_ZB), (const bf16*)(ws + OFF_WBR) + (size_t)1024 * 512, 1024, 512, false);
-        FAST_GEMM(EPI_GATE, (const bf16*)(ws + OFF_XB), (const bf16*)(ws + OFF_WMG) + (size_t)2 * 1024 * 1024, 1024, 1024, false);
-        FAST_GEMM(EPI_BR2, (const bf16*)(ws + OFF_ZC), (const bf16*)(ws + OFF_WBR) + (size_t)2 * 1024 * 512, 1024, 512, false);
+        { pg8::Gemm g_{(const pg8::bf16_t*)(ws + OFF_XB), (const pg8::bf16_t*)(ws + OFF_WMG), M, 3072, 1024}; ChainOrder S_; S_.init((int)gridDim.x, (int)blockIdx.x, 0);
+          EpiFast<EPI_GATE3> Ep_{E}; pg8::gemm_phase<EpiFast<EPI_GATE3>, ChainOrder, true, true>((PG8_LAS unsigned char*)lds, g_, S_, Ep_); }
+        { pg8::Gemm g_{(const pg8::bf16_t*)(ws + OFF_ZA), (const pg8::bf16_t*)(ws + OFF_WBR), 3 * M, 3072, 512}; ChainOrder S_; S_.init((int)gridDim.x, (int)blockIdx.x, 1);
+          EpiFast<EPI_BR3> Ep_{E}; pg8::gemm_phase<EpiFast<EPI_BR3>, ChainOrder, true, true>((PG8_LAS unsigned char*)lds, g_, S_, Ep_); }
         }
 #endif
         GSYNC();
@@ -1502,9 +1559,30 @@
 #endif
     }
 #if DO_TAIL
-    VRUN(256, M / 4, d_final(vb, vt, X, final_g));
-#endif
-}
+    VRUN(256, M / 4, d_final(vb, vt, X, I_final_g));
+#endif
+}
+#undef I_x
+#undef I_p
+#undef I_pos
+#undef I_norm_g
+#undef I_w_in
+#undef I_b_forget
+#undef I_pe_k
+#undef I_w1_k
+#undef I_b1_k
+#undef I_w2_k
+#undef I_pe_v
+#undef I_w1_v
+#undef I_b1_v
+#undef I_w2_v
+#undef I_diff_lam
+#undef I_subln
+#undef I_w_out
+#undef I_w_ple
+#undef I_w_pg
+#undef I_final_g
+#undef KIN
 
 extern "C" void kernel_launch(void* const* d_in, const int* in_sizes, int n_in, void* d_out, int out_size, void* d_ws, size_t ws_size, hipStream_t stream) {
     static int grid_blocks = 0;
@@ -1516,6 +1594,7 @@
         (void)hipOccupancyMaxActiveBlocksPerMultiprocessor(&per_cu, (const void*)mega, NT, LDS_BYTES);
         if (per_cu < 1) { fprintf(stderr, "kernel_launch: occupancy query says %d blocks per CU\n", per_cu); grid_blocks = -1; return; }
         grid_blocks = cus * 1;
+        if (grid_blocks != 256) { fprintf(stderr, "kernel_launch: built for a 256-CU device (got %d)\n", cus); grid_blocks = -1; return; }
     }
     if (grid_blocks < 0) return;
     (void)hipMemsetAsync((char*)d_ws + OFF_CTL, 0, 262144, stream);
```
